# Kernel tuning notes

Hardware: AMD Instinct MI355X
Metric: run time of the kernel (lower is better)

Reference implementation:

```python
"""One inference step of a 4-layer hybrid streaming encoder trunk (chunk-causal, CHUNK = 64).

Layer i uses token mixer (i mod 2): even layers = chunked band attention with a learned,
clipped relative-position bias (own chunk + 8 previous chunks); odd layers = Mamba-2 SSD
(grouped B/C, depthwise causal conv on x/B/C, chunked scan, SiLU gate, grouped RMSNorm).
Every layer is followed by a dense squared-ReLU MLP. Post-norm DeepNorm residuals:
x <- LayerNorm(ALPHA * x + sublayer(x)).

Inputs
  x_prompt    (BATCH, SEQ, D_MODEL)           first SEQ frames of new streams, positions 0..SEQ-1
  x_sample    (DEC_BATCH, DEC_SEQ, D_MODEL)   next frames of running streams, positions PAST_LEN..
  cache_k, cache_v (N_ATT_LAYERS, DEC_BATCH, min(WIN, PAST_LEN), N_HEADS, HEAD_DIM)
              newest K/V rows of the past still inside the 8-chunk left band
  state_ssm   (N_SSM_LAYERS, DEC_BATCH, SSM_HEADS, SSM_HEAD_DIM, D_STATE)  SSD recurrent state
  state_conv  (N_SSM_LAYERS, DEC_BATCH, CONV_WIDTH - 1, CONV_CH)          last x/B/C conv inputs
  then the weights (stacked per mixer type / per layer).

Output tuple
  y_prompt      (BATCH, SEQ, D_MODEL)
  y_sample      (DEC_BATCH, DEC_SEQ, D_MODEL)
  k_prompt      (N_ATT_LAYERS, BATCH, min(WIN, SEQ), N_HEADS, HEAD_DIM)   band K rows left by the prompt
  v_prompt      (N_ATT_LAYERS, BATCH, min(WIN, SEQ), N_HEADS, HEAD_DIM)
  ssm_prompt    (N_SSM_LAYERS, BATCH, SSM_HEADS, SSM_HEAD_DIM, D_STATE)
  conv_prompt   (N_SSM_LAYERS, BATCH, CONV_WIDTH - 1, CONV_CH)
  k_sample      (N_ATT_LAYERS, DEC_BATCH, DEC_SEQ, N_HEADS, HEAD_DIM)     new K rows of the sample frames
  v_sample      (N_ATT_LAYERS, DEC_BATCH, DEC_SEQ, N_HEADS, HEAD_DIM)
  ssm_sample    (N_SSM_LAYERS, DEC_BATCH, SSM_HEADS, SSM_HEAD_DIM, D_STATE)
  conv_sample   (N_SSM_LAYERS, DEC_BATCH, CONV_WIDTH - 1, CONV_CH)
"""
import math
import jax, jax.numpy as jnp
from jax import lax

D_MODEL = 1024
BATCH = 32
SEQ = 2048
DEPTH = 4
DEC_BATCH = 32
DEC_SEQ = 64
PAST_LEN = 4096

CHUNK = 64
N_LEFT_CHUNKS = 8
WIN = N_LEFT_CHUNKS * CHUNK
BAND = WIN + CHUNK
N_HEADS = 16
HEAD_DIM = D_MODEL // N_HEADS
REL_CLIP = 256
SSM_EXPAND = 2
D_INNER = SSM_EXPAND * D_MODEL
SSM_HEAD_DIM = 64
SSM_HEADS = D_INNER // SSM_HEAD_DIM
SSM_GROUPS = 8
HEADS_PER_GROUP = SSM_HEADS // SSM_GROUPS
D_STATE = 128
CONV_WIDTH = 4
CONV_CH = D_INNER + 2 * SSM_GROUPS * D_STATE
SSD_CHUNK = 64
D_FF = 4 * D_MODEL
N_ATT_LAYERS = (DEPTH + 1) // 2
N_SSM_LAYERS = DEPTH // 2
ALPHA = (2 * DEPTH) ** 0.25
BETA = (8 * DEPTH) ** -0.25
LN_EPS = 1e-5
RMS_EPS = 1e-5
NEG_INF = -1e30


def _layer_norm(x, g, b):
    xf = x.astype(jnp.float32)
    mu = jnp.mean(xf, axis=-1, keepdims=True)
    var = jnp.mean(jnp.square(xf - mu), axis=-1, keepdims=True)
    return ((xf - mu) * lax.rsqrt(var + LN_EPS) * g + b).astype(x.dtype)


def _band_attention(q, k, v, k_past, v_past, rel_table):
    """q,k,v: (B,T,H,Dh) new frames (first new frame is chunk-aligned);
    k_past,v_past: (B,P,H,Dh) newest P <= WIN past rows. Each query chunk attends to
    its own chunk and the 8 previous chunks, plus a per-head clipped relative bias."""
    bsz, t = q.shape[0], q.shape[1]
    p = k_past.shape[1]
    n_chunks = -(-t // CHUNK)
    pad_new = n_chunks * CHUNK - t
    qp = jnp.pad(q, ((0, 0), (0, pad_new), (0, 0), (0, 0)))
    kv_pad = ((0, 0), (WIN - p, pad_new), (0, 0), (0, 0))
    kbuf = jnp.pad(jnp.concatenate([k_past.astype(k.dtype), k], axis=1), kv_pad)
    vbuf = jnp.pad(jnp.concatenate([v_past.astype(v.dtype), v], axis=1), kv_pad)
    j = jnp.arange(BAND)
    r = jnp.arange(CHUNK)
    rel = jnp.clip(WIN + r[:, None] - j[None, :], -REL_CLIP, REL_CLIP) + REL_CLIP
    bias = rel_table[:, rel].astype(jnp.float32)
    scale = HEAD_DIM ** -0.5

    def one_chunk(c):
        start = c * CHUNK
        qc = lax.dynamic_slice_in_dim(qp, start, CHUNK, axis=1)
        kc = lax.dynamic_slice_in_dim(kbuf, start, BAND, axis=1)
        vc = lax.dynamic_slice_in_dim(vbuf, start, BAND, axis=1)
        s = jnp.einsum('bqhd,bkhd->bhqk', qc, kc).astype(jnp.float32) * scale + bias
        kidx = start + j
        valid = (kidx >= WIN - p) & (kidx < WIN + t)
        s = jnp.where(valid, s, NEG_INF)
        w = jax.nn.softmax(s, axis=-1).astype(vc.dtype)
        return jnp.einsum('bhqk,bkhd->bqhd', w, vc)

    out = lax.map(one_chunk, jnp.arange(n_chunks))
    out = jnp.moveaxis(out, 0, 1).reshape(bsz, n_chunks * CHUNK, N_HEADS, HEAD_DIM)
    return out[:, :t]


def _attention_mixer(x, k_past, v_past, w_qkv, rel_table, w_o):
    bsz, t, _ = x.shape
    qkv = (x @ w_qkv).reshape(bsz, t, 3, N_HEADS, HEAD_DIM)
    q, k, v = qkv[:, :, 0], qkv[:, :, 1], qkv[:, :, 2]
    o = _band_attention(q, k, v, k_past, v_past, rel_table)
    return (o.reshape(bsz, t, D_MODEL) @ w_o).astype(x.dtype), k, v


def _ssd_scan(xs, dt, a, bm, cm, h0):
    """Exact per-token SSD recurrence h_t = exp(dt_t a) h_{t-1} + dt_t x_t B_t^T, y_t = h_t C_t,
    evaluated in blocks of SSD_CHUNK. xs (B,T,G,R,P), dt (B,T,G,R), a (G,R),
    bm/cm (B,T,G,N), h0 (B,G,R,P,N). Zero-padded steps (dt = 0) leave the state unchanged."""
    bsz, t = xs.shape[0], xs.shape[1]
    n_chunks = -(-t // SSD_CHUNK)
    pad = n_chunks * SSD_CHUNK - t

    def to_chunks(u):
        u = jnp.pad(u, [(0, 0), (0, pad)] + [(0, 0)] * (u.ndim - 2))
        u = u.reshape((bsz, n_chunks, SSD_CHUNK) + u.shape[2:])
        return jnp.moveaxis(u, 1, 0)

    causal = jnp.tril(jnp.ones((SSD_CHUNK, SSD_CHUNK), dtype=bool))

    def step(h, inp):
        xc, dtc, bc, cc = inp
        cum = jnp.cumsum(dtc * a, axis=1)
        seg = cum[:, :, None] - cum[:, None, :]
        decay = jnp.exp(jnp.where(causal[None, :, :, None, None], seg, -jnp.inf))
        cb = jnp.einsum('btgn,bsgn->btsg', cc, bc)
        y = jnp.einsum('btsg,btsgr,bsgr,bsgrp->btgrp', cb, decay, dtc, xc)
        y = y + jnp.einsum('btgn,bgrpn->btgrp', cc, h) * jnp.exp(cum)[..., None]
        last = cum[:, -1]
        w_in = jnp.exp(last[:, None] - cum) * dtc
        h = h * jnp.exp(last)[..., None, None] + jnp.einsum('bsgn,bsgr,bsgrp->bgrpn', bc, w_in, xc)
        return h, y

    h, ys = lax.scan(step, h0, (to_chunks(xs), to_chunks(dt), to_chunks(bm), to_chunks(cm)))
    y = jnp.moveaxis(ys, 0, 1).reshape((bsz, n_chunks * SSD_CHUNK) + xs.shape[2:])[:, :t]
    return y, h


def _ssm_mixer(x, conv_state, ssm_state, w_in, conv_w, conv_b, dt_bias, a_log, d_skip, norm_w, w_out):
    bsz, t, _ = x.shape
    g, r, p, n = SSM_GROUPS, HEADS_PER_GROUP, SSM_HEAD_DIM, D_STATE
    proj = x @ w_in
    z = proj[..., :D_INNER]
    xbc = proj[..., D_INNER:D_INNER + CONV_CH]
    dt_raw = proj[..., D_INNER + CONV_CH:]
    xpad = jnp.concatenate([conv_state.astype(xbc.dtype), xbc], axis=1)
    conv = conv_b
    for kk in range(CONV_WIDTH):
        conv = conv + xpad[:, kk:kk + t] * conv_w[kk]
    new_conv = xpad[:, -(CONV_WIDTH - 1):]
    xbc = jax.nn.silu(conv)
    xs = xbc[..., :D_INNER].reshape(bsz, t, g, r, p)
    bm = xbc[..., D_INNER:D_INNER + g * n].reshape(bsz, t, g, n)
    cm = xbc[..., D_INNER + g * n:].reshape(bsz, t, g, n)
    dt = jax.nn.softplus((dt_raw + dt_bias).astype(jnp.float32)).reshape(bsz, t, g, r)
    a = -jnp.exp(a_log.astype(jnp.float32)).reshape(g, r)
    h0 = ssm_state.reshape(bsz, g, r, p, n).astype(jnp.float32)
    y, h = _ssd_scan(xs, dt, a, bm, cm, h0)
    y = y + d_skip.reshape(g, r)[..., None] * xs
    y = y.reshape(bsz, t, D_INNER) * jax.nn.silu(z.astype(jnp.float32))
    yg = y.reshape(bsz, t, g, D_INNER // g)
    yg = yg * lax.rsqrt(jnp.mean(jnp.square(yg), axis=-1, keepdims=True) + RMS_EPS)
    y = (yg.reshape(bsz, t, D_INNER) * norm_w).astype(x.dtype)
    return (y @ w_out).astype(x.dtype), new_conv, h.reshape(bsz, SSM_HEADS, SSM_HEAD_DIM, D_STATE)


def _mlp(x, w_up, w_down):
    return (jnp.square(jax.nn.relu(x @ w_up)) @ w_down).astype(x.dtype)


def setup_inputs(seed: int = 0) -> dict:
    key = jax.random.key(seed)
    ks = jax.random.split(key, 24)
    att_cache = min(WIN, PAST_LEN)

    def nrm(k, shape, s):
        return jax.random.normal(k, shape, jnp.float32) * s

    dt0 = jnp.exp(jax.random.uniform(ks[12], (N_SSM_LAYERS, SSM_HEADS), jnp.float32,
                                     math.log(1e-3), math.log(1e-1)))
    return {
        'x_prompt': nrm(ks[0], (BATCH, SEQ, D_MODEL), 1.0),
        'x_sample': nrm(ks[1], (DEC_BATCH, DEC_SEQ, D_MODEL), 1.0),
        'cache_k': nrm(ks[2], (N_ATT_LAYERS, DEC_BATCH, att_cache, N_HEADS, HEAD_DIM), 1.0),
        'cache_v': nrm(ks[3], (N_ATT_LAYERS, DEC_BATCH, att_cache, N_HEADS, HEAD_DIM), 1.0),
        'state_ssm': nrm(ks[4], (N_SSM_LAYERS, DEC_BATCH, SSM_HEADS, SSM_HEAD_DIM, D_STATE), 0.1),
        'state_conv': nrm(ks[5], (N_SSM_LAYERS, DEC_BATCH, CONV_WIDTH - 1, CONV_CH), 1.0),
        'w_qkv': nrm(ks[6], (N_ATT_LAYERS, D_MODEL, 3 * D_MODEL), D_MODEL ** -0.5),
        'rel_bias': nrm(ks[7], (N_ATT_LAYERS, N_HEADS, 2 * REL_CLIP + 1), 0.5),
        'w_attn_out': nrm(ks[8], (N_ATT_LAYERS, D_MODEL, D_MODEL), BETA * D_MODEL ** -0.5),
        'w_ssm_in': nrm(ks[9], (N_SSM_LAYERS, D_MODEL, D_INNER + CONV_CH + SSM_HEADS), D_MODEL ** -0.5),
        'conv_w': nrm(ks[10], (N_SSM_LAYERS, CONV_WIDTH, CONV_CH), CONV_WIDTH ** -0.5),
        'conv_b': nrm(ks[11], (N_SSM_LAYERS, CONV_CH), 0.02),
        'dt_bias': dt0 + jnp.log(-jnp.expm1(-dt0)),
        'a_log': jnp.log(jax.random.uniform(ks[13], (N_SSM_LAYERS, SSM_HEADS), jnp.float32, 1.0, 16.0)),
        'd_skip': 1.0 + nrm(ks[14], (N_SSM_LAYERS, SSM_HEADS), 0.1),
        'ssm_norm_w': 1.0 + nrm(ks[15], (N_SSM_LAYERS, D_INNER), 0.05),
        'w_ssm_out': nrm(ks[16], (N_SSM_LAYERS, D_INNER, D_MODEL), BETA * D_INNER ** -0.5),
        'ln_mix_g': 1.0 + nrm(ks[17], (DEPTH, D_MODEL), 0.05),
        'ln_mix_b': nrm(ks[18], (DEPTH, D_MODEL), 0.02),
        'w_ff_up': nrm(ks[19], (DEPTH, D_MODEL, D_FF), D_MODEL ** -0.5),
        'w_ff_down': nrm(ks[20], (DEPTH, D_FF, D_MODEL), BETA * D_FF ** -0.5),
        'ln_ff_g': 1.0 + nrm(ks[21], (DEPTH, D_MODEL), 0.05),
        'ln_ff_b': nrm(ks[22], (DEPTH, D_MODEL), 0.02),
    }


def reference(x_prompt, x_sample, cache_k, cache_v, state_ssm, state_conv,
              w_qkv, rel_bias, w_attn_out, w_ssm_in, conv_w, conv_b, dt_bias, a_log,
              d_skip, ssm_norm_w, w_ssm_out, ln_mix_g, ln_mix_b, w_ff_up, w_ff_down,
              ln_ff_g, ln_ff_b):
    bp = x_prompt.shape[0]
    keep = min(WIN, x_prompt.shape[1])
    xp, xs = x_prompt, x_sample
    kp_l, vp_l, ks_l, vs_l = [], [], [], []
    hp_l, cp_l, hs_l, cs_l = [], [], [], []
    for i in range(DEPTH):
        if i % 2 == 0:
            li = i // 2
            empty = jnp.zeros((bp, 0, N_HEADS, HEAD_DIM), xp.dtype)
            mp, kp, vp = _attention_mixer(xp, empty, empty, w_qkv[li], rel_bias[li], w_attn_out[li])
            ms, ksm, vsm = _attention_mixer(xs, cache_k[li], cache_v[li], w_qkv[li], rel_bias[li], w_attn_out[li])
            kp_l.append(kp[:, -keep:]); vp_l.append(vp[:, -keep:])
            ks_l.append(ksm); vs_l.append(vsm)
        else:
            li = i // 2
            args = (w_ssm_in[li], conv_w[li], conv_b[li], dt_bias[li], a_log[li], d_skip[li],
                    ssm_norm_w[li], w_ssm_out[li])
            conv0 = jnp.zeros((bp, CONV_WIDTH - 1, CONV_CH), xp.dtype)
            h00 = jnp.zeros((bp, SSM_HEADS, SSM_HEAD_DIM, D_STATE), jnp.float32)
            mp, cp, hp = _ssm_mixer(xp, conv0, h00, *args)
            ms, csm, hsm = _ssm_mixer(xs, state_conv[li], state_ssm[li], *args)
            hp_l.append(hp); cp_l.append(cp)
            hs_l.append(hsm); cs_l.append(csm)
        xp = _layer_norm(ALPHA * xp + mp, ln_mix_g[i], ln_mix_b[i])
        xs = _layer_norm(ALPHA * xs + ms, ln_mix_g[i], ln_mix_b[i])
        xp = _layer_norm(ALPHA * xp + _mlp(xp, w_ff_up[i], w_ff_down[i]), ln_ff_g[i], ln_ff_b[i])
        xs = _layer_norm(ALPHA * xs + _mlp(xs, w_ff_up[i], w_ff_down[i]), ln_ff_g[i], ln_ff_b[i])
    k_prompt = jnp.stack(kp_l)
    v_prompt = jnp.stack(vp_l)
    ssm_prompt = jnp.stack(hp_l)
    conv_prompt = jnp.stack(cp_l)
    k_sample = jnp.stack(ks_l)
    v_sample = jnp.stack(vs_l)
    ssm_sample = jnp.stack(hs_l)
    conv_sample = jnp.stack(cs_l)
    return (xp, xs, k_prompt, v_prompt, ssm_prompt, conv_prompt,
            k_sample, v_sample, ssm_sample, conv_sample)
```

## Files before the change

kernel.hip:

```cpp
#include <hip/hip_runtime.h>
#include <hip/hip_cooperative_groups.h>
#include <cstdio>
#include <cstdint>
namespace cg = cooperative_groups;
namespace pg8 {
#define PG8_LAS __attribute__((address_space(3)))
typedef unsigned short bf16_t;
typedef short bf16x8 __attribute__((ext_vector_type(8)));
typedef float f32x4 __attribute__((ext_vector_type(4)));
typedef unsigned u32x4 __attribute__((ext_vector_type(4)));
constexpr int BM = 256, BK = 64, HALF = 128, HTB = HALF * BK * 2  , STAGE_BYTES = 8 * HTB, NXCD = 8, WGM = 8;

__host__ __device__ __forceinline__ int lds_byte(int r, int c) { const int st = (r >> 4) * 2 + (c >> 5), rr = r & 15, cc = c & 31, ob = rr * 64 + cc * 2; return st * 1024 + (ob ^ (((ob >> 9) & 1) << 5)); }
__host__ __device__ __forceinline__ void stage_rc(int b, int& R, int& C) { const int st = b / 1024, sb = b % 1024, swz = sb ^ (((sb >> 9) & 1) << 5); R = (st >> 1) * 16 + swz / 64; C = (st & 1) * 32 + (swz % 64) / 2; }
__host__ __device__ __forceinline__ int perm32(int rho) { const int n = rho >> 4, i = rho & 15; return 8 * (i >> 2) + 4 * n + (i & 3); }

struct Unit { int pm, pn; };
struct Gemm { const bf16_t* A; const bf16_t* Bt; int M, N, K, lda; };

struct StaticOrder {
    int nM, nN, nwg, G, c;
    __host__ __device__ void init(int M, int N, int G_, int c_) { nM = M / BM; nN = N / BM; nwg = nM * nN; G = G_; c = c_; }
    __host__ __device__ bool next(int i, Unit& u) const {
        const long L = (long)i * G + c; if (L >= nwg) return false;
        int wgid = (int)L; { const int q = nwg / NXCD, r = nwg % NXCD, xcd = wgid % NXCD, off = wgid / NXCD; wgid = (xcd < r ? xcd * (q + 1) : r * (q + 1) + (xcd - r) * q) + off; }
        const int nig = WGM * nN, gid = wgid / nig, fm = gid * WGM, gsz = (nM - fm) < WGM ? (nM - fm) : WGM;
        u.pm = fm + ((wgid % nig) % gsz); u.pn = (wgid % nig) / gsz; return true;
    }
    __device__ __forceinline__ void a_ready(const Unit&) const {}
    __device__ __forceinline__ void done(const Unit&) const {}
};

__device__ __forceinline__ unsigned cvt_pk_bf16(float lo, float hi) { unsigned r; asm volatile("v_cvt_pk_bf16_f32 %0, %1, %2" : "=v"(r) : "v"(lo), "v"(hi)); return r; }
typedef float f32x2 __attribute__((ext_vector_type(2)));
template <class Epi, class Sched, bool ALIGN_EPI = false, bool SP2 = false>
__device__ __forceinline__ void gemm_phase(PG8_LAS unsigned char* lds, const Gemm g, const Sched& S, const Epi& E) {
    int tid_ = threadIdx.x; asm volatile("" : "+v"(tid_));
    const int tid = tid_, wid = __builtin_amdgcn_readfirstlane(tid >> 6), lane = tid & 63, wr = wid >> 2, wc = wid & 3, fr = lane & 15, fq = lane >> 4;
    const int K = g.K, nt = K / BK;
    unsigned voffA[2], voffB[2];
#pragma unroll
    for (int i = 0; i < 2; ++i) { int R, C; stage_rc(tid * 16 + i * 8192, R, C); const int Rb = Epi::PERM ? ((R & ~31) + perm32(R & 31)) : R;
        voffA[i] = (unsigned)(R * g.lda + C) * 2u; voffB[i] = (unsigned)(Rb * K + C) * 2u; }
    const size_t kstep = (size_t)(BK * 2);
    const size_t hstepA = (size_t)HALF * g.lda * 2, hstepB = (size_t)HALF * K * 2;
    const size_t tstepA = 2 * hstepA, tstepB = 2 * hstepB;
    const unsigned ldsw = (unsigned)wid * 1024u;
    const int aoff = lds_byte(wr * 64 + fr, fq * 8), boff = lds_byte(wc * 32 + fr, fq * 8);
#define PG8_SA(b, h) (((b) * 2 + (h)) * HTB)
#define PG8_SB(b, h) ((4 + (b) * 2 + (h)) * HTB)
#define PG8_STAGE(bufoff, gbase, voff) do { _Pragma("unroll") for (int _i = 0; _i < 2; ++_i) \
        __builtin_amdgcn_global_load_lds((const unsigned*)((const char*)(gbase) + (voff)[_i]), (PG8_LAS unsigned*)(lds + (bufoff) + ldsw + _i * 8192), 16, 0, 0); } while (0)
#define PG8_LDA(dst, b, h) do { _Pragma("unroll") for (int m = 0; m < 4; ++m) _Pragma("unroll") for (int k = 0; k < 2; ++k) dst[m][k] = *(const PG8_LAS bf16x8*)(lds + PG8_SA(b, h) + aoff + m * 2048 + k * 1024); } while (0)
#define PG8_LDB(dst, b, h) do { _Pragma("unroll") for (int n = 0; n < 2; ++n) _Pragma("unroll") for (int k = 0; k < 2; ++k) dst[n][k] = *(const PG8_LAS bf16x8*)(lds + PG8_SB(b, h) + boff + n * 2048 + k * 1024); } while (0)
#define PG8_MMA(ai, bj, At, Bt) do { __builtin_amdgcn_s_setprio(1); _Pragma("unroll") for (int m = 0; m < 4; ++m) _Pragma("unroll") for (int n = 0; n < 2; ++n) _Pragma("unroll") for (int k = 0; k < 2; ++k) \
        acc[ai][bj][m][n] = __builtin_amdgcn_mfma_f32_16x16x32_bf16(Bt[n][k], At[m][k], acc[ai][bj][m][n], 0, 0, 0); __builtin_amdgcn_s_setprio(0); } while (0)
#define PG8_WAIT_V(n) asm volatile("s_waitcnt vmcnt(" #n ")" ::: "memory")
#define PG8_WAIT_L(n) asm volatile("s_waitcnt lgkmcnt(" #n ")" ::: "memory")
#define PG8_BAR __builtin_amdgcn_s_barrier()
#define PG8_SCHED __builtin_amdgcn_sched_barrier(0)
    Unit cur, nxt; int ui = 0;
    if (!S.next(0, cur)) return;
    f32x4 acc[2][2][4][2];
#pragma unroll
    for (int a = 0; a < 2; ++a)
#pragma unroll
        for (int b = 0; b < 2; ++b)
#pragma unroll
            for (int m = 0; m < 4; ++m)
#pragma unroll
                for (int n = 0; n < 2; ++n) acc[a][b][m][n] = (f32x4){0.f, 0.f, 0.f, 0.f};
    bf16x8 At[4][2], B0[2][2], B1[2][2];
    const char* cA = (const char*)g.A + (size_t)cur.pm * tstepA; const char* cB = (const char*)g.Bt + (size_t)cur.pn * tstepB;
    S.a_ready(cur);
    if constexpr (SP2) {
        PG8_STAGE(PG8_SB(0, 0), cB, voffB); PG8_STAGE(PG8_SB(0, 1), cB + hstepB, voffB); PG8_STAGE(PG8_SA(0, 0), cA, voffA); PG8_STAGE(PG8_SA(0, 1), cA + hstepA, voffA);
        if (wr == 1) PG8_BAR;
        PG8_WAIT_V(2); PG8_BAR;
        PG8_STAGE(PG8_SB(1, 0), cB + kstep, voffB); PG8_STAGE(PG8_SA(1, 0), cA + kstep, voffA); PG8_STAGE(PG8_SB(1, 1), cB + hstepB + kstep, voffB);
        PG8_WAIT_V(6); PG8_BAR;
    } else {
        PG8_STAGE(PG8_SB(0, 0), cB, voffB); PG8_STAGE(PG8_SA(0, 0), cA, voffA); PG8_STAGE(PG8_SB(0, 1), cB + hstepB, voffB); PG8_STAGE(PG8_SA(0, 1), cA + hstepA, voffA);
        if (wr == 1) PG8_BAR;
        PG8_WAIT_V(4); PG8_BAR;
        PG8_STAGE(PG8_SB(1, 0), cB + kstep, voffB); PG8_STAGE(PG8_SA(1, 0), cA + kstep, voffA); PG8_STAGE(PG8_SB(1, 1), cB + hstepB + kstep, voffB);
        PG8_WAIT_V(6); PG8_BAR;
    }
    for (;;) {
        const bool has_next = S.next(ui + 1, nxt);
        const char* nA = has_next ? (const char*)g.A + (size_t)nxt.pm * tstepA : cA; const char* nB = has_next ? (const char*)g.Bt + (size_t)nxt.pn * tstepB : cB;
        for (int t = 0; t < nt; t += 2) {
            const bool last = (t == nt - 2);
            const char* a1 = cA + (size_t)(t + 1) * kstep;
            const char* a2 = last ? nA : cA + (size_t)(t + 2) * kstep; const char* b2 = last ? nB : cB + (size_t)(t + 2) * kstep;
            const char* a3 = a2 + kstep; const char* b3 = b2 + kstep;
            if (last && has_next) S.a_ready(nxt);
            if constexpr (SP2) {
            PG8_LDB(B0, 0, 0); PG8_LDB(B1, 0, 1); PG8_SCHED; PG8_LDA(At, 0, 0); PG8_STAGE(PG8_SA(1, 1), a1 + hstepA, voffA);
            PG8_WAIT_V(8); PG8_WAIT_L(0); PG8_BAR; PG8_MMA(0, 0, At, B0); PG8_MMA(0, 1, At, B1); PG8_BAR; PG8_SCHED;
            PG8_LDA(At, 0, 1); PG8_STAGE(PG8_SB(0, 0), b2, voffB); PG8_STAGE(PG8_SB(0, 1), b2 + hstepB, voffB); PG8_STAGE(PG8_SA(0, 0), a2, voffA);
            PG8_WAIT_V(8); PG8_WAIT_L(0); PG8_BAR; PG8_MMA(1, 0, At, B0); PG8_MMA(1, 1, At, B1); PG8_BAR; PG8_SCHED;
            PG8_LDB(B0, 1, 0); PG8_LDB(B1, 1, 1); PG8_SCHED; PG8_LDA(At, 1, 0); PG8_STAGE(PG8_SA(0, 1), a2 + hstepA, voffA);
            PG8_WAIT_V(8); PG8_WAIT_L(0); PG8_BAR; PG8_MMA(0, 0, At, B0); PG8_MMA(0, 1, At, B1); PG8_BAR; PG8_SCHED;
            PG8_LDA(At, 1, 1); PG8_STAGE(PG8_SB(1, 0), b3, voffB); PG8_STAGE(PG8_SB(1, 1), b3 + hstepB, voffB); PG8_STAGE(PG8_SA(1, 0), a3, voffA);
            PG8_WAIT_V(8); PG8_WAIT_L(0); PG8_BAR; PG8_MMA(1, 0, At, B0); PG8_MMA(1, 1, At, B1); PG8_BAR; PG8_SCHED;
            } else {
            PG8_LDB(B0, 0, 0); PG8_SCHED; PG8_LDA(At, 0, 0); PG8_STAGE(PG8_SA(1, 1), a1 + hstepA, voffA);
            PG8_WAIT_L(8); PG8_BAR; PG8_WAIT_L(0); PG8_MMA(0, 0, At, B0); PG8_BAR; PG8_SCHED;
            PG8_LDB(B1, 0, 1); PG8_STAGE(PG8_SB(0, 0), b2, voffB);
            PG8_BAR; PG8_WAIT_L(0); PG8_MMA(0, 1, At, B1); PG8_BAR;
            PG8_LDA(At, 0, 1); PG8_STAGE(PG8_SA(0, 0), a2, voffA);
            PG8_BAR; PG8_WAIT_L(0); PG8_MMA(1, 0, At, B0); PG8_BAR; PG8_SCHED;
            PG8_STAGE(PG8_SB(0, 1), b2 + hstepB, voffB);
            PG8_WAIT_V(6); PG8_BAR; PG8_MMA(1, 1, At, B1); PG8_BAR;
            PG8_LDB(B0, 1, 0); PG8_SCHED; PG8_LDA(At, 1, 0); PG8_STAGE(PG8_SA(0, 1), a2 + hstepA, voffA);
            PG8_WAIT_L(8); PG8_BAR; PG8_WAIT_L(0); PG8_MMA(0, 0, At, B0); PG8_BAR; PG8_SCHED;
            PG8_LDB(B1, 1, 1); PG8_STAGE(PG8_SB(1, 0), b3, voffB);
            PG8_BAR; PG8_WAIT_L(0); PG8_MMA(0, 1, At, B1); PG8_BAR;
            PG8_LDA(At, 1, 1); PG8_STAGE(PG8_SA(1, 0), a3, voffA);
            PG8_BAR; PG8_WAIT_L(0); PG8_MMA(1, 0, At, B0); PG8_BAR; PG8_SCHED;
            PG8_STAGE(PG8_SB(1, 1), b3 + hstepB, voffB);
            PG8_WAIT_V(6); PG8_BAR; PG8_MMA(1, 1, At, B1); PG8_BAR;
            }
        }
        if constexpr (ALIGN_EPI) { if (wr == 0) PG8_BAR; }
        if constexpr (!Epi::AFTER_DRAIN) { E(acc, cur, wr, wc, fr, fq); S.done(cur); }
        if (!has_next) break;
#pragma unroll
        for (int a = 0; a < 2; ++a)
#pragma unroll
            for (int b = 0; b < 2; ++b)
#pragma unroll
                for (int m = 0; m < 4; ++m)
#pragma unroll
                    for (int n = 0; n < 2; ++n) acc[a][b][m][n] = (f32x4){0.f, 0.f, 0.f, 0.f};
        cur = nxt; cA = nA; cB = nB; ++ui;
        if constexpr (ALIGN_EPI) { if (wr == 1) PG8_BAR; }
    }
    PG8_WAIT_V(0);
    if constexpr (!ALIGN_EPI) { if (wr == 0) PG8_BAR; }
    PG8_BAR;
    if constexpr (Epi::AFTER_DRAIN) { E.fused(acc, cur, wr, wc, fr, fq, lds, wid, lane); S.done(cur); }
#undef PG8_SA
#undef PG8_SB
#undef PG8_STAGE
#undef PG8_LDA
#undef PG8_LDB
#undef PG8_MMA
#undef PG8_WAIT_V
#undef PG8_WAIT_L
#undef PG8_BAR
#undef PG8_SCHED
}
}
#define LAS __attribute__((address_space(3)))
typedef unsigned short bf16;
typedef float f32x4 __attribute__((ext_vector_type(4)));
typedef float f32x16 __attribute__((ext_vector_type(16)));
typedef short bf16x8 __attribute__((ext_vector_type(8)));
typedef short s16x4 __attribute__((ext_vector_type(4)));
typedef unsigned u32x4 __attribute__((ext_vector_type(4)));
typedef unsigned u32x2 __attribute__((ext_vector_type(2)));
typedef float f32x2_t __attribute__((ext_vector_type(2)));
typedef __bf16 bf16x2_t __attribute__((ext_vector_type(2)));

constexpr int D = 1024, MP = 65536, MS = 2048, M = MP + MS, DFF = 4096;
constexpr int LDP = 6144, NPROJ = 6176, NPROJ_PAD = 6400;
constexpr float ALPHA = 1.6817928305074290f, LN_EPS = 1e-5f, RMS_EPS = 1e-5f, LOG2E = 1.4426950408889634f;
constexpr size_t O_KP = 69206016, O_VP = 102760448, O_HP = 136314880, O_CP = 153092096, O_KS = 153878528, O_VS = 158072832, O_HS = 162267136, O_CS = 179044352;
constexpr size_t MiB = 1u << 20;
constexpr size_t WS_WA = 1 * MiB, WS_WB = 14 * MiB, WS_WUP = 18 * MiB, WS_WDN = 26 * MiB, WS_XB = 34 * MiB, WS_DT = 166 * MiB, WS_BIG = 175 * MiB;
constexpr size_t WS_O = WS_BIG + 396 * MiB, WS_CK = WS_BIG + 528 * MiB, WS_CV = WS_BIG + 560 * MiB, WS_END = WS_BIG + 792 * MiB;
constexpr size_t WS_AUX = WS_END, WS_ST0 = WS_AUX, WS_ST1 = WS_AUX + 2304 * 1024, WS_CSA = WS_AUX + 4608 * 1024, WS_BWA = WS_CSA + 32 * 1024, WS_CSU = WS_CSA + 64 * 1024, WS_BWU = WS_CSA + 80 * 1024, WS_END2 = WS_AUX + 5 * MiB;
constexpr float FXS = 1048576.f, FXI = 1.f / 1048576.f;
typedef long long i64x2_t __attribute__((ext_vector_type(2)));
constexpr int LDS_BYTES = 147456;

__device__ __forceinline__ unsigned pk2(float lo, float hi) { f32x2_t v = {lo, hi}; bf16x2_t b = __builtin_convertvector(v, bf16x2_t); return __builtin_bit_cast(unsigned, b); }
__device__ __forceinline__ float bf2f(unsigned short u) { return __uint_as_float((unsigned)u << 16); }
__device__ __forceinline__ float bflo(unsigned u) { return __uint_as_float(u << 16); }
__device__ __forceinline__ float bfhi(unsigned u) { return __uint_as_float(u & 0xffff0000u); }
__device__ __forceinline__ float fexp2(float x) { return __builtin_amdgcn_exp2f(x); }
__device__ __forceinline__ float frcp(float x) { return __builtin_amdgcn_rcpf(x); }
__device__ __forceinline__ float silu_f(float v) { return v * frcp(1.0f + fexp2(-v * LOG2E)); }
__device__ __forceinline__ int crow(int r, int hi) { return (r & 3) + 8 * (r >> 2) + 4 * hi; }
__device__ __forceinline__ bf16x8 pack8(const f32x16& x, int s) {
    u32x4 p; p.x = pk2(x[8 * s], x[8 * s + 1]); p.y = pk2(x[8 * s + 2], x[8 * s + 3]); p.z = pk2(x[8 * s + 4], x[8 * s + 5]); p.w = pk2(x[8 * s + 6], x[8 * s + 7]);
    return __builtin_bit_cast(bf16x8, p);
}
#define MFMA32(a, b, c) __builtin_amdgcn_mfma_f32_32x32x16_bf16((a), (b), (c), 0, 0, 0)
__device__ __forceinline__ float wave_sum(float v) {
#pragma unroll
    for (int o = 1; o < 64; o <<= 1) v += __shfl_xor(v, o);
    return v;
}

namespace pg8 {
struct RowNorm {
    const float* st; const float* cs; const float* bw;
    float mu[2][4], rs[2][4]; f32x4 c[2][2], b[2][2];
    __device__ __forceinline__ void load(const Unit& u, int wr, int wc, int fr, int fq) {
        if (!st) return;
#pragma unroll
        for (int ai = 0; ai < 2; ++ai)
#pragma unroll
            for (int m = 0; m < 4; ++m) { const float* sp = st + 8 * (unsigned)(u.pm * BM + ai * HALF + wr * 64 + m * 16 + fr); const f32x4 pa = *(const f32x4*)sp, pb = *(const f32x4*)(sp + 4);
                const float mean = ((pa[0] + pa[2]) + (pb[0] + pb[2])) * (1.f / 1024.f), var = ((pa[1] + pa[3]) + (pb[1] + pb[3])) * (1.f / 1024.f) - mean * mean; mu[ai][m] = mean; rs[ai][m] = 1.0f / sqrtf(var + LN_EPS); }
        const int cb = u.pn * BM + wc * 32 + 8 * fq;
#pragma unroll
        for (int bj = 0; bj < 2; ++bj)
#pragma unroll
            for (int n = 0; n < 2; ++n) { c[bj][n] = *(const f32x4*)(cs + cb + bj * HALF + 4 * n); b[bj][n] = *(const f32x4*)(bw + cb + bj * HALF + 4 * n); }
    }
    __device__ __forceinline__ f32x4 apply(const f32x4 a, int ai, int m, int bj, int n) const { return st ? (a - c[bj][n] * mu[ai][m]) * rs[ai][m] + b[bj][n] : a; }
};
struct EpiQKV {
    static constexpr bool PERM = true, AFTER_DRAIN = false;
    bf16_t* QKV; float* out; int li; const float* st; const float* cs; const float* bw;
    __device__ __forceinline__ void operator()(const f32x4 (&acc)[2][2][4][2], const Unit& u, int wr, int wc, int fr, int fq) const {
        asm volatile("" : "+v"(fr));
        RowNorm rn; rn.st = st; rn.cs = cs; rn.bw = bw; rn.load(u, wr, wc, fr, fq);
        float* fdst = nullptr;
        if (u.pn >= 4) {
            const bool isv = u.pn >= 8;
            if (u.pm < 256) { const int b = u.pm >> 3, tt = u.pm & 7; if (tt >= 6) fdst = out + (isv ? O_VP : O_KP) + ((size_t)(li * 32 + b) * 512 + (size_t)(tt - 6) * 256) * 1024; }
            else fdst = out + (isv ? O_VS : O_KS) + ((size_t)li * 2048 + (size_t)(u.pm - 256) * 256) * 1024;
        }
        const int col0 = u.pn * BM + wc * 32 + 8 * fq, colk = (u.pn & 3) * BM + wc * 32 + 8 * fq;
#pragma unroll
        for (int ai = 0; ai < 2; ++ai)
#pragma unroll
            for (int m = 0; m < 4; ++m) { const int rl = ai * HALF + wr * 64 + m * 16 + fr; bf16_t* rowp = QKV + (unsigned)((u.pm * BM + rl) * 3072 + col0);
#pragma unroll
                for (int bj = 0; bj < 2; ++bj) { const f32x4 v0 = rn.apply(acc[ai][bj][m][0], ai, m, bj, 0), v1 = rn.apply(acc[ai][bj][m][1], ai, m, bj, 1);
                    u32x4 w; w.x = pk2(v0[0], v0[1]); w.y = pk2(v0[2], v0[3]); w.z = pk2(v1[0], v1[1]); w.w = pk2(v1[2], v1[3]);
                    *(u32x4*)(rowp + bj * HALF) = w;
                    if (fdst) { float* fp = fdst + (unsigned)(rl * 1024 + colk + bj * HALF); *(f32x4*)fp = v0; *(f32x4*)(fp + 4) = v1; } }
                asm volatile("" ::: "memory"); }
    }
};
struct EpiBf16Plain {
    static constexpr bool PERM = true, AFTER_DRAIN = false;
    bf16_t* O; int ldc; int relu2; const float* st; const float* cs; const float* bw;
    __device__ __forceinline__ void operator()(const f32x4 (&acc)[2][2][4][2], const Unit& u, int wr, int wc, int fr, int fq) const {
        asm volatile("" : "+v"(fr));
        RowNorm rn; rn.st = st; rn.cs = cs; rn.bw = bw; rn.load(u, wr, wc, fr, fq);
        const int col0 = u.pn * BM + wc * 32 + 8 * fq;
#pragma unroll
        for (int ai = 0; ai < 2; ++ai)
#pragma unroll
            for (int m = 0; m < 4; ++m) { const int rl = ai * HALF + wr * 64 + m * 16 + fr; bf16_t* rowp = O + (unsigned)((u.pm * BM + rl) * ldc + col0);
#pragma unroll
                for (int bj = 0; bj < 2; ++bj) { f32x4 v0 = rn.apply(acc[ai][bj][m][0], ai, m, bj, 0), v1 = rn.apply(acc[ai][bj][m][1], ai, m, bj, 1);
                    if (relu2) { v0 = __builtin_elementwise_max(v0, (f32x4){0.f, 0.f, 0.f, 0.f}); v1 = __builtin_elementwise_max(v1, (f32x4){0.f, 0.f, 0.f, 0.f}); v0 = v0 * v0; v1 = v1 * v1; }
                    u32x4 w; w.x = pk2(v0[0], v0[1]); w.y = pk2(v0[2], v0[3]); w.z = pk2(v1[0], v1[1]); w.w = pk2(v1[2], v1[3]);
                    *(u32x4*)(rowp + bj * HALF) = w; } }
    }
};
struct EpiSsmIn {
    static constexpr bool PERM = true, AFTER_DRAIN = false;
    bf16_t* P; float* DT; const float* st; const float* cs; const float* bw;
    __device__ __forceinline__ void operator()(const f32x4 (&acc)[2][2][4][2], const Unit& u, int wr, int wc, int fr, int fq) const {
        asm volatile("" : "+v"(fr));
        RowNorm rn; rn.st = st; rn.cs = cs; rn.bw = bw; rn.load(u, wr, wc, fr, fq);
        if (u.pn < 24) {
            const int col0 = u.pn * BM + wc * 32 + 8 * fq;
#pragma unroll
            for (int ai = 0; ai < 2; ++ai)
#pragma unroll
                for (int m = 0; m < 4; ++m) { const int rl = ai * HALF + wr * 64 + m * 16 + fr; bf16_t* rowp = P + (unsigned)((u.pm * BM + rl) * LDP + col0);
#pragma unroll
                    for (int bj = 0; bj < 2; ++bj) { const f32x4 v0 = rn.apply(acc[ai][bj][m][0], ai, m, bj, 0), v1 = rn.apply(acc[ai][bj][m][1], ai, m, bj, 1);
                        u32x4 w; w.x = pk2(v0[0], v0[1]); w.y = pk2(v0[2], v0[3]); w.z = pk2(v1[0], v1[1]); w.w = pk2(v1[2], v1[3]);
                        *(u32x4*)(rowp + bj * HALF) = w; }
                    asm volatile("" ::: "memory"); }
        } else if (wc == 0) {
#pragma unroll
            for (int ai = 0; ai < 2; ++ai)
#pragma unroll
                for (int m = 0; m < 4; ++m) { const int rl = ai * HALF + wr * 64 + m * 16 + fr; float* fp = DT + (unsigned)((u.pm * BM + rl) * 32 + 8 * fq);
                    *(f32x4*)fp = rn.apply(acc[ai][0][m][0], ai, m, 0, 0); *(f32x4*)(fp + 4) = rn.apply(acc[ai][0][m][1], ai, m, 0, 1); }
        }
    }
};
struct EpiResid {
    static constexpr bool PERM = true, AFTER_DRAIN = false;
    bf16_t* XB; const float* st_in; const float* gin; const float* bin; float* st_out; PG8_LAS float* P;
    static constexpr int DEPTH = 1;
    __device__ __forceinline__ void operator()(const f32x4 (&acc)[2][2][4][2], const Unit& u, int wr, int wc, int fr, int fq) const {
        asm volatile("" : "+v"(fr));
        const int col0 = u.pn * BM + wc * 32 + 8 * fq;
        const unsigned rowb0 = (unsigned)(u.pm * BM + wr * 64 + fr);
        u32x4 xv[DEPTH + 1][2]; f32x4 pa[DEPTH + 1], pb[DEPTH + 1];
#define RES_LOAD(q_) do { const unsigned row_ = rowb0 + (unsigned)((((q_) >> 2) * HALF) + ((q_) & 3) * 16); const bf16_t* rp_ = XB + row_ * D + col0; \
            xv[(q_) % (DEPTH + 1)][0] = *(const u32x4*)rp_; xv[(q_) % (DEPTH + 1)][1] = *(const u32x4*)(rp_ + HALF); \
            if (st_in) { pa[(q_) % (DEPTH + 1)] = *(const f32x4*)(st_in + 8 * row_); pb[(q_) % (DEPTH + 1)] = *(const f32x4*)(st_in + 8 * row_ + 4); } } while (0)
#pragma unroll
        for (int q = 0; q < DEPTH; ++q) RES_LOAD(q);
#pragma unroll
        for (int q = 0; q < 8; ++q) {
            const int ai = q >> 2, m = q & 3, sl = q % (DEPTH + 1);
            if (q + DEPTH < 8) RES_LOAD(q + DEPTH);
            f32x4 gq[2][2], bq[2][2];
            if (st_in) { int c_ = col0; asm volatile("" : "+v"(c_));
#pragma unroll
                for (int bj = 0; bj < 2; ++bj) { gq[bj][0] = *(const f32x4*)(gin + c_ + bj * HALF); gq[bj][1] = *(const f32x4*)(gin + c_ + bj * HALF + 4); bq[bj][0] = *(const f32x4*)(bin + c_ + bj * HALF); bq[bj][1] = *(const f32x4*)(bin + c_ + bj * HALF + 4); } }
            asm volatile("" ::: "memory");
            const unsigned row = rowb0 + (unsigned)(ai * HALF + m * 16);
            bf16_t* rowb = XB + row * D + col0;
            float mean = 0.f, rstd = 1.f;
            if (st_in) { mean = ((pa[sl][0] + pa[sl][2]) + (pb[sl][0] + pb[sl][2])) * (1.f / 1024.f); rstd = 1.0f / sqrtf(((pa[sl][1] + pa[sl][3]) + (pb[sl][1] + pb[sl][3])) * (1.f / 1024.f) - mean * mean + LN_EPS); }
            float s1 = 0.f, s2 = 0.f;
#pragma unroll
            for (int bj = 0; bj < 2; ++bj) {
                const u32x4 xw = xv[sl][bj];
                f32x4 x0 = (f32x4){bflo(xw.x), bfhi(xw.x), bflo(xw.y), bfhi(xw.y)}, x1 = (f32x4){bflo(xw.z), bfhi(xw.z), bflo(xw.w), bfhi(xw.w)};
                if (st_in) { x0 = (x0 - mean) * rstd * gq[bj][0] + bq[bj][0]; x1 = (x1 - mean) * rstd * gq[bj][1] + bq[bj][1]; }
                const f32x4 v0 = x0 * ALPHA + acc[ai][bj][m][0], v1 = x1 * ALPHA + acc[ai][bj][m][1];
                u32x4 w; w.x = pk2(v0[0], v0[1]); w.y = pk2(v0[2], v0[3]); w.z = pk2(v1[0], v1[1]); w.w = pk2(v1[2], v1[3]); *(u32x4*)(rowb + bj * HALF) = w;
                s1 += ((v0[0] + v0[1]) + (v0[2] + v0[3])) + ((v1[0] + v1[1]) + (v1[2] + v1[3]));
                s2 += ((v0[0] * v0[0] + v0[1] * v0[1]) + (v0[2] * v0[2] + v0[3] * v0[3])) + ((v1[0] * v1[0] + v1[1] * v1[1]) + (v1[2] * v1[2] + v1[3] * v1[3])); }
            s1 += __shfl_xor(s1, 16); s2 += __shfl_xor(s2, 16); s1 += __shfl_xor(s1, 32); s2 += __shfl_xor(s2, 32);
            if (fq == 0) *(PG8_LAS f32x2_t*)(P + ((ai * HALF + wr * 64 + m * 16 + fr) * 4 + wc) * 2) = (f32x2_t){s1, s2};
        }
#undef RES_LOAD
        asm volatile("s_waitcnt lgkmcnt(0)" ::: "memory"); __builtin_amdgcn_s_barrier(); asm volatile("" ::: "memory");
        const int tid = (wr * 4 + wc) * 64 + fq * 16 + fr;
        if (tid < 256) { const f32x4 qa = *(const PG8_LAS f32x4*)(P + tid * 8), qb = *(const PG8_LAS f32x4*)(P + tid * 8 + 4);
            *(f32x2_t*)(st_out + 8 * (unsigned)(u.pm * BM + tid) + 2 * u.pn) = (f32x2_t){(qa[0] + qa[2]) + (qb[0] + qb[2]), (qa[1] + qa[3]) + (qb[1] + qb[3])}; }
    }
};
}
#define XB_TMO      128
#define XB_XCNT(j)  (256  + 64 * (j))
#define XB_XSUB(j)  (1280 + 64 * (j))
#define XB_XGEN(j)  (2304 + 64 * (j))
#define XB_TOP      3328
#define XB_TOPGEN   3392
#define XCD_BAR_WORDS 3456
#define XB_SPIN_CAP (1u << 18)

__device__ __forceinline__ unsigned xb_ld(unsigned* p)              { return __hip_atomic_load(p, __ATOMIC_RELAXED, __HIP_MEMORY_SCOPE_AGENT); }
__device__ __forceinline__ unsigned xb_add(unsigned* p, unsigned v) { return __hip_atomic_fetch_add(p, v, __ATOMIC_RELAXED, __HIP_MEMORY_SCOPE_AGENT); }
__device__ __forceinline__ unsigned xb_xcc_id() { return (unsigned)__builtin_amdgcn_s_getreg((3 << 11) | 20) & 0xFu; }
#define XB_SPIN(cond, bar) do { unsigned _sp = 0; while (cond) { __builtin_amdgcn_s_sleep(1); \
    if ((++_sp & 255u) == 0u) { if (xb_ld(&(bar)[XB_TMO])) break; if (_sp > XB_SPIN_CAP) { atomicAdd(&(bar)[XB_TMO], 1u); break; } } } } while (0)

struct XcdBarrier {
    unsigned* bar; unsigned x;
    volatile LAS unsigned* st;
};

__device__ __forceinline__ XcdBarrier xcd_barrier_post(unsigned* bar, volatile LAS unsigned* st) {
    XcdBarrier b; b.bar = bar; b.x = xb_xcc_id(); b.st = st;
    if (threadIdx.x == 0) (void)xb_add(&bar[XB_XCNT(b.x)], 1u);
    return b;
}
__device__ __forceinline__ void xcd_barrier_complete(unsigned* bar, unsigned x, unsigned& nloc, unsigned& nx) {
    const unsigned G = gridDim.x * gridDim.y * gridDim.z;
    unsigned sum, cnt, mine, sp = 0u;
    for (;;) {
        sum = 0u; cnt = 0u; mine = 0u;
#pragma unroll
        for (unsigned j = 0; j < 16; ++j) { const unsigned c = xb_ld(&bar[XB_XCNT(j)]); sum += c; cnt += (c > 0u) ? 1u : 0u; mine = (j == x) ? c : mine; }
        if (sum == G) break;
        __builtin_amdgcn_s_sleep(1);
        if ((++sp & 255u) == 0u) { if (xb_ld(&bar[XB_TMO])) break; if (sp > XB_SPIN_CAP) { atomicAdd(&bar[XB_TMO], 1u); break; } }
    }
    nloc = mine > 0u ? mine : 1u; nx = cnt > 0u ? cnt : 1u;
}

__device__ __forceinline__ void xcd_barrier(const XcdBarrier& b) {
    asm volatile("s_waitcnt vmcnt(0)" ::: "memory");
    __syncthreads();
    if (threadIdx.x == 0) {
        unsigned* bar = b.bar;
        __builtin_amdgcn_s_waitcnt(0);
        unsigned nloc = b.st[0], nx = b.st[1];
        if (nloc == 0u) { xcd_barrier_complete(bar, b.x, nloc, nx); b.st[0] = nloc; b.st[1] = nx; }
        const unsigned old = xb_add(&bar[XB_XSUB(b.x)], 1u);
        const unsigned gen = old / nloc;
        if (old + 1u == (gen + 1u) * nloc) {
            __builtin_amdgcn_fence(__ATOMIC_RELEASE, "agent");
            asm volatile("s_waitcnt vmcnt(0)" ::: "memory");
            const unsigned og = xb_add(&bar[XB_TOP], 1u);
            const unsigned tg = og / nx;
            if (og + 1u == (tg + 1u) * nx) xb_add(&bar[XB_TOPGEN], 1u);
            else XB_SPIN(xb_ld(&bar[XB_TOPGEN]) == tg, bar);
            __builtin_amdgcn_fence(__ATOMIC_ACQUIRE, "agent");
            xb_add(&bar[XB_XGEN(b.x)], 1u);
            asm volatile("s_waitcnt vmcnt(0)" ::: "memory");
        } else {
            XB_SPIN(xb_ld(&bar[XB_XGEN(b.x)]) == gen, bar);
            __builtin_amdgcn_fence(__ATOMIC_ACQUIRE, "agent");
            asm volatile("s_waitcnt vmcnt(0)" ::: "memory");
        }
    }
    __syncthreads();
}

struct Args { const float* in[25]; int ph_lo, ph_hi; };
#define AIN(k) (a.in[(k) + z])
struct Frame { unsigned char* lds; int tid, lane, wave, G, bid; };

__device__ __forceinline__ void transpose_item(const float* W, int K, int N, bf16* WT, float* scr, int item, int lane) {
    const int nblk = N / 32, kb = item / nblk, nb = item % nblk, k0 = 64 * kb, n0 = 32 * nb;
#pragma unroll 8
    for (int i = 0; i < 32; ++i) { const int kk = 2 * i + (lane >> 5); scr[kk * 33 + (lane & 31)] = W[(size_t)(k0 + kk) * N + n0 + (lane & 31)]; }
    asm volatile("s_waitcnt lgkmcnt(0)" ::: "memory");
    const int c = lane & 7;
#pragma unroll
    for (int j = 0; j < 4; ++j) { const int n = (lane >> 3) + 8 * j; const float* s = scr + (8 * c) * 33 + n;
        u32x4 o; o.x = pk2(s[0 * 33], s[1 * 33]); o.y = pk2(s[2 * 33], s[3 * 33]); o.z = pk2(s[4 * 33], s[5 * 33]); o.w = pk2(s[6 * 33], s[7 * 33]);
        *(u32x4*)(WT + (size_t)(n0 + n) * K + k0 + 8 * c) = o; }
    asm volatile("s_waitcnt lgkmcnt(0)" ::: "memory");
}
__device__ __forceinline__ void transpose_fold_item(const float* W, int K, int N, bf16* WT, const float* g, const float* b, float* cs, float* bw, float* scr, int nb, int lane) {
    const int n0 = 32 * nb; float csp = 0.f, bwp = 0.f;
    for (int k0 = 0; k0 < K; k0 += 64) {
#pragma unroll 8
        for (int i = 0; i < 32; ++i) { const int kk = 2 * i + (lane >> 5); const float w = W[(size_t)(k0 + kk) * N + n0 + (lane & 31)];
            const float wg = w * g[k0 + kk]; const float wr = bflo(pk2(wg, 0.f) & 0xffffu); scr[kk * 33 + (lane & 31)] = wr; csp += wr; bwp += w * b[k0 + kk]; }
        asm volatile("s_waitcnt lgkmcnt(0)" ::: "memory");
        const int c = lane & 7;
#pragma unroll
        for (int j = 0; j < 4; ++j) { const int n = (lane >> 3) + 8 * j; const float* s = scr + (8 * c) * 33 + n;
            u32x4 o; o.x = pk2(s[0 * 33], s[1 * 33]); o.y = pk2(s[2 * 33], s[3 * 33]); o.z = pk2(s[4 * 33], s[5 * 33]); o.w = pk2(s[6 * 33], s[7 * 33]);
            *(u32x4*)(WT + (size_t)(n0 + n) * K + k0 + 8 * c) = o; }
        asm volatile("s_waitcnt lgkmcnt(0)" ::: "memory");
    }
    csp += __shfl_xor(csp, 32); bwp += __shfl_xor(bwp, 32);
    if (lane < 32) { cs[n0 + lane] = csp; bw[n0 + lane] = bwp; }
}
__device__ __forceinline__ void cvt_stream(const float* src, bf16* dst, size_t n, size_t gtid, size_t gthreads) {
    for (size_t i = gtid * 8; i < n; i += gthreads * 8) { const f32x4 a = *(const f32x4*)(src + i), b = *(const f32x4*)(src + i + 4);
        u32x4 o; o.x = pk2(a[0], a[1]); o.y = pk2(a[2], a[3]); o.z = pk2(b[0], b[1]); o.w = pk2(b[2], b[3]); *(u32x4*)(dst + i) = o; }
}
__device__ __forceinline__ void convert_phase(const Frame& F, const Args& a, int z, int L) {
    unsigned char* ws = (unsigned char*)AIN(24); float* outp = (float*)AIN(23); const int li = L >> 1; const bool ssm = (L & 1);
    float* scr = (float*)(F.lds + F.wave * 16384);
    const int gw = F.bid * 8 + F.wave, NGW = F.G * 8;
    const float* Wa = ssm ? AIN(9) + (size_t)li * D * NPROJ : AIN(6) + (size_t)li * D * 3072; const int Na = ssm ? NPROJ : 3072;
    const float* Wb = ssm ? AIN(16) + (size_t)li * 2048 * D : AIN(8) + (size_t)li * D * D; const int Kb = ssm ? 2048 : D;
    const float* Wu = AIN(19) + (size_t)L * D * DFF; const float* Wd = AIN(20) + (size_t)L * DFF * D;
    const bool foldA = (L > 0);
    const float* gA = AIN(21) + (L - 1) * D; const float* bA = AIN(22) + (L - 1) * D;
    const float* gU = AIN(17) + L * D; const float* bU = AIN(18) + L * D;
    const int Ia = foldA ? Na / 32 : (D / 64) * (Na / 32), Ib = (Kb / 64) * (D / 32), Iu = DFF / 32, Id = (DFF / 64) * (D / 32);
    const int NIT = Ia + Ib + Iu + Id;
    for (int it = gw; it < NIT; it += NGW) {
        int r = it;
        if (r < Iu) { transpose_fold_item(Wu, D, DFF, (bf16*)(ws + WS_WUP), gU, bU, (float*)(ws + WS_CSU), (float*)(ws + WS_BWU), scr, r, F.lane); continue; } r -= Iu;
        if (r < Ia) { if (foldA) transpose_fold_item(Wa, D, Na, (bf16*)(ws + WS_WA), gA, bA, (float*)(ws + WS_CSA), (float*)(ws + WS_BWA), scr, r, F.lane);
                      else transpose_item(Wa, D, Na, (bf16*)(ws + WS_WA), scr, r, F.lane); continue; } r -= Ia;
        if (r < Ib) { transpose_item(Wb, Kb, D, (bf16*)(ws + WS_WB), scr, r, F.lane); continue; } r -= Ib;
        transpose_item(Wd, DFF, D, (bf16*)(ws + WS_WDN), scr, r, F.lane);
    }
    const size_t gtid = (size_t)F.bid * 512 + F.tid, gth = (size_t)F.G * 512;
    if (!ssm) {
        cvt_stream(AIN(2) + (size_t)li * 32 * 512 * 1024, (bf16*)(ws + WS_CK), (size_t)32 * 512 * 1024, gtid, gth);
        cvt_stream(AIN(3) + (size_t)li * 32 * 512 * 1024, (bf16*)(ws + WS_CV), (size_t)32 * 512 * 1024, gtid, gth);
    }
    if (L == 0) {
        const size_t n = (size_t)M * D, np = (size_t)MP * D;
        bf16* XB = (bf16*)(ws + WS_XB);
        for (size_t i = gtid * 8; i < n; i += gth * 8) { const float* src = i < np ? AIN(0) + i : AIN(1) + (i - np);
            const f32x4 x0 = *(const f32x4*)src, x1 = *(const f32x4*)(src + 4);
            u32x4 o; o.x = pk2(x0[0], x0[1]); o.y = pk2(x0[2], x0[3]); o.z = pk2(x1[0], x1[1]); o.w = pk2(x1[2], x1[3]); *(u32x4*)(XB + i) = o; }
    }
}
__device__ __forceinline__ void ln_phase(const Frame& F, float* X, const bf16* XB, const float* g, const float* b) {
    const int gw = F.bid * 8 + F.wave, NGW = F.G * 8;
    f32x4 gv[4], bv[4];
#pragma unroll
    for (int j = 0; j < 4; ++j) { gv[j] = *(const f32x4*)(g + 4 * F.lane + 256 * j); bv[j] = *(const f32x4*)(b + 4 * F.lane + 256 * j); }
    for (int m = gw; m < M; m += NGW) {
        f32x4* xr = (f32x4*)(X + (size_t)m * D) + F.lane;
        const u32x2* xb = (const u32x2*)(XB + (size_t)m * D) + F.lane;
        f32x4 v[4]; float s = 0.f;
#pragma unroll
        for (int j = 0; j < 4; ++j) { const u32x2 w = xb[64 * j]; v[j] = (f32x4){bflo(w.x), bfhi(w.x), bflo(w.y), bfhi(w.y)}; s += (v[j][0] + v[j][1]) + (v[j][2] + v[j][3]); }
        const float mean = wave_sum(s) * (1.f / D); float s2 = 0.f;
#pragma unroll
        for (int j = 0; j < 4; ++j) { v[j] = v[j] - mean; s2 += (v[j][0] * v[j][0] + v[j][1] * v[j][1]) + (v[j][2] * v[j][2] + v[j][3] * v[j][3]); }
        const float rstd = 1.f / sqrtf(wave_sum(s2) * (1.f / D) + LN_EPS);
#pragma unroll
        for (int j = 0; j < 4; ++j) xr[64 * j] = v[j] * rstd * gv[j] + bv[j];
    }
}

__device__ __forceinline__ void attn_phase(const Frame& F, const float* relb, const bf16* QKV, const bf16* CK, const bf16* CV, bf16* O) {
    float* tbl = (float*)F.lds;
    for (int i = F.tid; i < 16 * 513; i += 512) tbl[i] = relb[i] * LOG2E;
    __syncthreads();
    unsigned char* vt = F.lds + 36864 + F.wave * 9216;
    const int lane = F.lane, l31 = lane & 31, hh = lane >> 5;
    const int i16 = lane & 15, q4 = i16 >> 2, p4 = i16 & 3, dblk = (lane >> 4) & 1;
    const int gw = F.bid * 8 + F.wave, NGW = F.G * 8;
    constexpr int NITEM = (32 * 32 + 32) * 32;
    constexpr float C2 = 0.125f * LOG2E;
    for (int it = gw; it < NITEM; it += NGW) {
        const bool smp = it >= 32768;
        const int r = smp ? it - 32768 : it;
        const int qh = r & 1, h = (r >> 1) & 15, c = smp ? 0 : (r >> 5) & 31, b = smp ? (r >> 5) : (r >> 10);
        const size_t qrow0 = smp ? (size_t)MP + b * 64 + 32 * qh : (size_t)b * 2048 + 64 * c + 32 * qh;
        bf16x8 qf[4];
#pragma unroll
        for (int ks = 0; ks < 4; ++ks) qf[ks] = *(const bf16x8*)(QKV + (qrow0 + l31) * 3072 + h * 64 + 16 * ks + 8 * hh);
        f32x16 o0, o1;
#pragma unroll
        for (int i = 0; i < 16; ++i) { o0[i] = 0.f; o1[i] = 0.f; }
        float mrun = -1e30f, lsum = 0.f;
        const float* tb = tbl + h * 513;
        const float cbias = tb[512];
        const int jb0 = smp ? 0 : (c >= 8 ? 0 : 8 - c);
        for (int jb = jb0; jb <= 8; ++jb) {
            const bf16 *Kp, *Vp; int pitch;
            if (!smp) { Kp = QKV + ((size_t)b * 2048 + 64 * (c - 8 + jb)) * 3072 + 1024 + h * 64; Vp = Kp + 1024; pitch = 3072; }
            else if (jb < 8) { Kp = CK + ((size_t)b * 512 + 64 * jb) * 1024 + h * 64; Vp = CV + ((size_t)b * 512 + 64 * jb) * 1024 + h * 64; pitch = 1024; }
            else { Kp = QKV + ((size_t)MP + b * 64) * 3072 + 1024 + h * 64; Vp = Kp + 1024; pitch = 3072; }
            bf16x8 kf[2][4], vr[8];
#pragma unroll
            for (int rb = 0; rb < 2; ++rb)
#pragma unroll
                for (int ks = 0; ks < 4; ++ks) kf[rb][ks] = *(const bf16x8*)(Kp + (size_t)(32 * rb + l31) * pitch + 16 * ks + 8 * hh);
#pragma unroll
            for (int i = 0; i < 8; ++i) vr[i] = *(const bf16x8*)(Vp + (size_t)(8 * i + (lane >> 3)) * pitch + 8 * (lane & 7));
            asm volatile("" ::: "memory");
#pragma unroll
            for (int i = 0; i < 8; ++i) *(bf16x8*)(vt + ((8 * i + (lane >> 3)) * 72 + 8 * (lane & 7)) * 2) = vr[i];
            asm volatile("" ::: "memory");
            f32x16 s0, s1;
#pragma unroll
            for (int i = 0; i < 16; ++i) { s0[i] = 0.f; s1[i] = 0.f; }
#pragma unroll
            for (int ks = 0; ks < 4; ++ks) { s0 = MFMA32(kf[0][ks], qf[ks], s0); s1 = MFMA32(kf[1][ks], qf[ks], s1); }
            if (jb <= 3) {
#pragma unroll
                for (int i = 0; i < 16; ++i) { s0[i] = s0[i] * C2 + cbias; s1[i] = s1[i] * C2 + cbias; }
            } else {
                const int dbase = 64 * (8 - jb) + 32 * qh + l31 + 256;
#pragma unroll
                for (int i = 0; i < 16; ++i) { const int k0 = crow(i, hh); int i0 = dbase - k0, i1 = dbase - k0 - 32; i0 = i0 > 512 ? 512 : i0; i1 = i1 > 512 ? 512 : i1;
                    s0[i] = s0[i] * C2 + tb[i0]; s1[i] = s1[i] * C2 + tb[i1]; }
            }
            float mx = s0[0];
#pragma unroll
            for (int i = 1; i < 16; ++i) mx = fmaxf(mx, s0[i]);
#pragma unroll
            for (int i = 0; i < 16; ++i) mx = fmaxf(mx, s1[i]);
            mx = fmaxf(mx, __shfl_xor(mx, 32));
            const float mnew = fmaxf(mrun, mx), alpha = fexp2(mrun - mnew);
            mrun = mnew;
            float ps = 0.f;
#pragma unroll
            for (int i = 0; i < 16; ++i) { s0[i] = fexp2(s0[i] - mnew); s1[i] = fexp2(s1[i] - mnew); ps += s0[i] + s1[i]; }
            lsum = lsum * alpha + ps;
#pragma unroll
            for (int i = 0; i < 16; ++i) { o0[i] *= alpha; o1[i] *= alpha; }
#pragma unroll
            for (int rb = 0; rb < 2; ++rb)
#pragma unroll
                for (int s2 = 0; s2 < 2; ++s2) {
                    const bf16x8 pf = pack8(rb ? s1 : s0, s2);
                    const int k0 = 32 * rb + 16 * s2 + 4 * hh + q4;
#pragma unroll
                    for (int db = 0; db < 2; ++db) {
                        const int cb = 32 * db + 16 * dblk + 4 * p4;
                        const s16x4 lo = __builtin_amdgcn_ds_read_tr16_b64_v4i16((LAS s16x4*)(vt + (k0 * 72 + cb) * 2));
                        const s16x4 hi = __builtin_amdgcn_ds_read_tr16_b64_v4i16((LAS s16x4*)(vt + ((k0 + 8) * 72 + cb) * 2));
                        const bf16x8 va = __builtin_shufflevector(lo, hi, 0, 1, 2, 3, 4, 5, 6, 7);
                        if (db == 0) o0 = MFMA32(va, pf, o0); else o1 = MFMA32(va, pf, o1);
                    }
                }
            asm volatile("" ::: "memory");
        }
        const float inv = 1.0f / (lsum + __shfl_xor(lsum, 32));
        bf16* orow = O + (qrow0 + l31) * D + h * 64 + 4 * hh;
#pragma unroll
        for (int i4 = 0; i4 < 4; ++i4) {
            u32x2 w0; w0.x = pk2(o0[4 * i4] * inv, o0[4 * i4 + 1] * inv); w0.y = pk2(o0[4 * i4 + 2] * inv, o0[4 * i4 + 3] * inv); *(u32x2*)(orow + 8 * i4) = w0;
            u32x2 w1; w1.x = pk2(o1[4 * i4] * inv, o1[4 * i4 + 1] * inv); w1.y = pk2(o1[4 * i4 + 2] * inv, o1[4 * i4 + 3] * inv); *(u32x2*)(orow + 32 + 8 * i4) = w1;
        }
    }
}
constexpr int SX_XT = 0, SX_XWT = 36864, SX_BT = 73728, SX_BS = 92160, SX_CS = 109568, SX_DT = 126976, SX_CUM = SX_DT + 1024, SX_WIN = SX_DT + 2048, SX_PART = SX_DT + 3072;
__device__ __forceinline__ void ssd_phase(const Frame& F, const Args& a, int z, int li, bf16* PROJ, const float* DT, bf16* dryXB) {
    float* outp = (float*)AIN(23);
    unsigned char* lds = F.lds;
    bf16* Xt = (bf16*)(lds + SX_XT); bf16* Xwt = (bf16*)(lds + SX_XWT); bf16* Bt = (bf16*)(lds + SX_BT); bf16* Bs = (bf16*)(lds + SX_BS); bf16* Cs = (bf16*)(lds + SX_CS);
    float* dts = (float*)(lds + SX_DT); float* cums = (float*)(lds + SX_CUM); float* wins = (float*)(lds + SX_WIN); float* part = (float*)(lds + SX_PART);
    const int tid = F.tid, lane = F.lane, wave = F.wave, l31 = lane & 31, hh = lane >> 5;
    const int r = wave >> 1, half = wave & 1;
    const float* conv_w = AIN(10) + (size_t)li * 4 * 4096; const float* conv_b = AIN(11) + (size_t)li * 4096;
    const float* dt_bias = AIN(12) + li * 32; const float* a_log = AIN(13) + li * 32; const float* d_skip = AIN(14) + li * 32; const float* norm_w = AIN(15) + (size_t)li * 2048;
    for (int item = F.bid; item < 512; item += F.G) {
        const bool smp = item >= 256; const int bg = item & 255, b = bg >> 3, g = bg & 7;
        const size_t row0 = smp ? (size_t)MP + b * 64 : (size_t)b * 2048; const int nchunks = smp ? 1 : 32;
        const int hglob = g * 4 + r;
        const float Dr = d_skip[hglob];
        f32x16 hT[4];
        const size_t hoff = (((size_t)(li * 32 + b) * 32 + hglob) * 64 + 32 * half + l31) * 128 + 4 * hh;
        if (smp) { const float* hs = AIN(4) + hoff;
#pragma unroll
            for (int nb = 0; nb < 4; ++nb)
#pragma unroll
                for (int i4 = 0; i4 < 4; ++i4) { const f32x4 v = *(const f32x4*)(hs + 32 * nb + 8 * i4); hT[nb][4 * i4] = v[0]; hT[nb][4 * i4 + 1] = v[1]; hT[nb][4 * i4 + 2] = v[2]; hT[nb][4 * i4 + 3] = v[3]; }
        } else {
#pragma unroll
            for (int nb = 0; nb < 4; ++nb)
#pragma unroll
                for (int i = 0; i < 16; ++i) hT[nb][i] = 0.f;
        }
        float dt_pf = (tid < 256) ? DT[(row0 + lane) * 32 + g * 4 + wave] : 0.f;
#pragma unroll 1
        for (int c = 0; c < nchunks; ++c) {
            const size_t rowc = row0 + 64 * c;
            int lane_ = F.lane; asm volatile("" : "+v"(lane_));
            const int lane = lane_, l31 = lane & 31, hh = lane >> 5, tid = wave * 64 + lane;
            const int role = lane < 32 ? 0 : (lane < 48 ? 1 : 2);
            const int chbase = role == 0 ? g * 256 + 8 * lane : (role == 1 ? 2048 + g * 128 + 8 * (lane - 32) : 3072 + g * 128 + 8 * (lane - 48));
            if (tid < 256) {
                const int hr = g * 4 + wave;
                const float raw = dt_pf + dt_bias[hr];
                if (c + 1 < nchunks) dt_pf = DT[(rowc + 64 + lane) * 32 + hr];
                const float dt = raw > 20.f ? raw : log1pf(__expf(raw));
                const float am = -__expf(a_log[hr]) * LOG2E;
                float v = dt * am;
#pragma unroll
                for (int o = 1; o < 64; o <<= 1) { const float n = __shfl_up(v, o); if (lane >= o) v += n; }
                const float last = __shfl(v, 63);
                dts[wave * 64 + lane] = dt; cums[wave * 64 + lane] = v; wins[wave * 64 + lane] = fexp2(last - v) * dt;
            }
            __syncthreads();
            {
                const bf16* src = PROJ + 2048 + chbase;
                u32x4 raw[11];
#pragma unroll
                for (int i = 0; i < 11; ++i) {
                    const int rr = 8 * wave - 3 + i;
                    if (rr >= 0 || c > 0) raw[i] = *(const u32x4*)(src + (size_t)((long)rowc + rr) * LDP);
                    else if (!smp) raw[i] = (u32x4){0u, 0u, 0u, 0u};
                    else { const float* sc = AIN(5) + ((size_t)(li * 32 + b) * 3 + (3 + rr)) * 4096 + chbase; const f32x4 s0 = *(const f32x4*)sc, s1 = *(const f32x4*)(sc + 4);
                        raw[i] = (u32x4){pk2(s0[0], s0[1]), pk2(s0[2], s0[3]), pk2(s1[0], s1[1]), pk2(s1[2], s1[3])}; }
                }
                if (c == nchunks - 1 && wave == 7) {
                    float* co = outp + (smp ? O_CS : O_CP) + ((size_t)(li * 32 + b) * 3) * 4096 + chbase;
#pragma unroll
                    for (int k = 0; k < 3; ++k) { const u32x4 rw = raw[8 + k];
                        *(f32x4*)(co + k * 4096) = (f32x4){bflo(rw.x), bfhi(rw.x), bflo(rw.y), bfhi(rw.y)}; *(f32x4*)(co + k * 4096 + 4) = (f32x4){bflo(rw.z), bfhi(rw.z), bflo(rw.w), bfhi(rw.w)}; }
                }
                float win8[8];
                { const float* wp = wins + (lane < 32 ? (lane >> 3) : 0) * 64 + 8 * wave;
                  const f32x4 wa = *(const f32x4*)wp, wb = *(const f32x4*)(wp + 4);
                  win8[0] = wa[0]; win8[1] = wa[1]; win8[2] = wa[2]; win8[3] = wa[3]; win8[4] = wb[0]; win8[5] = wb[1]; win8[6] = wb[2]; win8[7] = wb[3]; }
#pragma unroll
                for (int hb = 0; hb < 2; ++hb) {
                    f32x4 wv[4], bvv;
#pragma unroll
                    for (int k = 0; k < 4; ++k) wv[k] = *(const f32x4*)(conv_w + k * 4096 + chbase + 4 * hb);
                    bvv = *(const f32x4*)(conv_b + chbase + 4 * hb);
                    unsigned pc[4][4];
#pragma unroll
                    for (int e4 = 0; e4 < 4; ++e4) {
                        const int e = 4 * hb + e4;
                        float xv[11];
#pragma unroll
                        for (int i = 0; i < 11; ++i) { const unsigned wd = raw[i][e >> 1]; xv[i] = (e & 1) ? bfhi(wd) : bflo(wd); }
                        const float w0 = wv[0][e4], w1 = wv[1][e4], w2 = wv[2][e4], w3 = wv[3][e4], bb = bvv[e4];
                        float o[8];
#pragma unroll
                        for (int j = 0; j < 8; ++j) o[j] = silu_f(bb + w0 * xv[j] + w1 * xv[j + 1] + w2 * xv[j + 2] + w3 * xv[j + 3]);
#pragma unroll
                        for (int j2 = 0; j2 < 4; ++j2) pc[e4][j2] = pk2(o[2 * j2], o[2 * j2 + 1]);
                        if (role == 0) {
                            *(u32x4*)(Xt + (8 * lane + e) * 72 + 8 * wave) = (u32x4){pc[e4][0], pc[e4][1], pc[e4][2], pc[e4][3]};
                            *(u32x4*)(Xwt + (8 * lane + e) * 72 + 8 * wave) = (u32x4){pk2(o[0] * win8[0], o[1] * win8[1]), pk2(o[2] * win8[2], o[3] * win8[3]), pk2(o[4] * win8[4], o[5] * win8[5]), pk2(o[6] * win8[6], o[7] * win8[7])};
                        } else if (role == 1) {
                            *(u32x4*)(Bt + (8 * (lane - 32) + e) * 72 + 8 * wave) = (u32x4){pc[e4][0], pc[e4][1], pc[e4][2], pc[e4][3]};
                        }
                    }
                    if (role != 0) {
                        bf16* dst = (role == 1 ? Bs + 8 * (lane - 32) : Cs + 8 * (lane - 48)) + (8 * wave) * 136 + 4 * hb;
#pragma unroll
                        for (int j2 = 0; j2 < 4; ++j2) {
                            u32x2 lo, hi;
                            lo.x = __builtin_amdgcn_perm(pc[1][j2], pc[0][j2], 0x05040100u); hi.x = __builtin_amdgcn_perm(pc[1][j2], pc[0][j2], 0x07060302u);
                            lo.y = __builtin_amdgcn_perm(pc[3][j2], pc[2][j2], 0x05040100u); hi.y = __builtin_amdgcn_perm(pc[3][j2], pc[2][j2], 0x07060302u);
                            *(u32x2*)(dst + (2 * j2) * 136) = lo; *(u32x2*)(dst + (2 * j2 + 1) * 136) = hi;
                        }
                    }
                }
            }
            __syncthreads();
            bf16* zr0 = PROJ + (rowc + l31) * LDP + g * 256 + 64 * r + 32 * half + 4 * hh; bf16* zr1 = zr0 + (size_t)32 * LDP;
            u32x2 zp0[4], zp1[4];
#pragma unroll
            for (int i4 = 0; i4 < 4; ++i4) { zp0[i4] = *(const u32x2*)(zr0 + 8 * i4); zp1[i4] = *(const u32x2*)(zr1 + 8 * i4); }
            f32x16 cb00, cb01, cb11;
#pragma unroll
            for (int i = 0; i < 16; ++i) { cb00[i] = 0.f; cb01[i] = 0.f; cb11[i] = 0.f; }
#pragma unroll
            for (int ns = 0; ns < 8; ++ns) {
                const bf16x8 a0 = *(const bf16x8*)(Bs + l31 * 136 + 16 * ns + 8 * hh), a1 = *(const bf16x8*)(Bs + (32 + l31) * 136 + 16 * ns + 8 * hh);
                const bf16x8 c0 = *(const bf16x8*)(Cs + l31 * 136 + 16 * ns + 8 * hh), c1 = *(const bf16x8*)(Cs + (32 + l31) * 136 + 16 * ns + 8 * hh);
                cb00 = MFMA32(a0, c0, cb00); cb01 = MFMA32(a0, c1, cb01); cb11 = MFMA32(a1, c1, cb11);
            }
            const float* cumr = cums + r * 64; const float* dtr = dts + r * 64;
            const float cum_t0 = cumr[l31], cum_t1 = cumr[32 + l31];
#pragma unroll
            for (int i4 = 0; i4 < 4; ++i4) {
                const f32x4 cs0 = *(const f32x4*)(cumr + 8 * i4 + 4 * hh), cs1 = *(const f32x4*)(cumr + 32 + 8 * i4 + 4 * hh);
                const f32x4 ds0 = *(const f32x4*)(dtr + 8 * i4 + 4 * hh), ds1 = *(const f32x4*)(dtr + 32 + 8 * i4 + 4 * hh);
#pragma unroll
                for (int j = 0; j < 4; ++j) { const int i = 4 * i4 + j, s = 8 * i4 + 4 * hh + j;
                    float v00 = cb00[i] * fexp2(fminf(cum_t0 - cs0[j], 0.f)) * ds0[j]; v00 = (s <= l31) ? v00 : 0.f; v00 += (s == l31) ? Dr : 0.f; cb00[i] = v00;
                    cb01[i] = cb01[i] * fexp2(fminf(cum_t1 - cs0[j], 0.f)) * ds0[j];
                    float v11 = cb11[i] * fexp2(fminf(cum_t1 - cs1[j], 0.f)) * ds1[j]; v11 = (s <= l31) ? v11 : 0.f; v11 += (s == l31) ? Dr : 0.f; cb11[i] = v11; }
            }
            f32x16 y0, y1;
#pragma unroll
            for (int i = 0; i < 16; ++i) { y0[i] = 0.f; y1[i] = 0.f; }
#pragma unroll
            for (int nb = 0; nb < 4; ++nb)
#pragma unroll
                for (int s2 = 0; s2 < 2; ++s2) {
                    const bf16x8 ha = pack8(hT[nb], s2);
                    const int n0 = 32 * nb + 16 * s2 + 4 * hh;
                    const s16x4 c0l = *(const s16x4*)(Cs + l31 * 136 + n0), c0h = *(const s16x4*)(Cs + l31 * 136 + n0 + 8);
                    const s16x4 c1l = *(const s16x4*)(Cs + (32 + l31) * 136 + n0), c1h = *(const s16x4*)(Cs + (32 + l31) * 136 + n0 + 8);
                    y0 = MFMA32(ha, __builtin_shufflevector(c0l, c0h, 0, 1, 2, 3, 4, 5, 6, 7), y0);
                    y1 = MFMA32(ha, __builtin_shufflevector(c1l, c1h, 0, 1, 2, 3, 4, 5, 6, 7), y1);
                }
            { const float e0 = fexp2(cum_t0), e1 = fexp2(cum_t1);
#pragma unroll
              for (int i = 0; i < 16; ++i) { y0[i] *= e0; y1[i] *= e1; } }
            { const bf16* xrow = Xt + (64 * r + 32 * half + l31) * 72;
#pragma unroll
              for (int s2 = 0; s2 < 2; ++s2) {
                  const s16x4 x0l = *(const s16x4*)(xrow + 16 * s2 + 4 * hh), x0h = *(const s16x4*)(xrow + 16 * s2 + 4 * hh + 8);
                  const s16x4 x1l = *(const s16x4*)(xrow + 32 + 16 * s2 + 4 * hh), x1h = *(const s16x4*)(xrow + 32 + 16 * s2 + 4 * hh + 8);
                  const bf16x8 xa0 = __builtin_shufflevector(x0l, x0h, 0, 1, 2, 3, 4, 5, 6, 7), xa1 = __builtin_shufflevector(x1l, x1h, 0, 1, 2, 3, 4, 5, 6, 7);
                  y0 = MFMA32(xa0, pack8(cb00, s2), y0);
                  y1 = MFMA32(xa0, pack8(cb01, s2), y1);
                  y1 = MFMA32(xa1, pack8(cb11, s2), y1);
              } }
            {
                float ss0 = 0.f, ss1 = 0.f;
#pragma unroll
                for (int i4 = 0; i4 < 4; ++i4) {
                    const u32x2 z0 = zp0[i4], z1 = zp1[i4];
                    const float za[4] = {bflo(z0.x), bfhi(z0.x), bflo(z0.y), bfhi(z0.y)}, zb[4] = {bflo(z1.x), bfhi(z1.x), bflo(z1.y), bfhi(z1.y)};
#pragma unroll
                    for (int j = 0; j < 4; ++j) { const float v0 = y0[4 * i4 + j] * silu_f(za[j]), v1 = y1[4 * i4 + j] * silu_f(zb[j]); y0[4 * i4 + j] = v0; y1[4 * i4 + j] = v1; ss0 += v0 * v0; ss1 += v1 * v1; }
                }
                ss0 += __shfl_xor(ss0, 32); ss1 += __shfl_xor(ss1, 32);
                if (hh == 0) { part[l31 * 8 + wave] = ss0; part[(32 + l31) * 8 + wave] = ss1; }
                __syncthreads();
                const f32x4 pa = *(const f32x4*)(part + l31 * 8), pb = *(const f32x4*)(part + l31 * 8 + 4), pc = *(const f32x4*)(part + (32 + l31) * 8), pd = *(const f32x4*)(part + (32 + l31) * 8 + 4);
                const float t0 = ((pa[0] + pa[1]) + (pa[2] + pa[3])) + ((pb[0] + pb[1]) + (pb[2] + pb[3])), t1 = ((pc[0] + pc[1]) + (pc[2] + pc[3])) + ((pd[0] + pd[1]) + (pd[2] + pd[3]));
                const float r0 = 1.0f / sqrtf(t0 * (1.f / 256.f) + RMS_EPS), r1 = 1.0f / sqrtf(t1 * (1.f / 256.f) + RMS_EPS);
                const float* nwp = norm_w + g * 256 + 64 * r + 32 * half + 4 * hh;
#pragma unroll
                for (int i4 = 0; i4 < 4; ++i4) { const f32x4 nw = *(const f32x4*)(nwp + 8 * i4);
                    u32x2 w0; w0.x = pk2(y0[4 * i4] * r0 * nw[0], y0[4 * i4 + 1] * r0 * nw[1]); w0.y = pk2(y0[4 * i4 + 2] * r0 * nw[2], y0[4 * i4 + 3] * r0 * nw[3]); if (!dryXB) *(u32x2*)(zr0 + 8 * i4) = w0; else if (g < 4) *(u32x2*)(dryXB + (rowc + l31) * 1024 + g * 256 + 64 * r + 32 * half + 4 * hh + 8 * i4) = w0;
                    u32x2 w1; w1.x = pk2(y1[4 * i4] * r1 * nw[0], y1[4 * i4 + 1] * r1 * nw[1]); w1.y = pk2(y1[4 * i4 + 2] * r1 * nw[2], y1[4 * i4 + 3] * r1 * nw[3]); if (!dryXB) *(u32x2*)(zr1 + 8 * i4) = w1; else if (g < 4) *(u32x2*)(dryXB + (rowc + 32 + l31) * 1024 + g * 256 + 64 * r + 32 * half + 4 * hh + 8 * i4) = w1; }
            }
            { const float dec = fexp2(cumr[63]);
#pragma unroll
              for (int nb = 0; nb < 4; ++nb)
#pragma unroll
                  for (int i = 0; i < 16; ++i) hT[nb][i] *= dec;
              const bf16* xw = Xwt + (64 * r + 32 * half + l31) * 72 + 8 * hh;
#pragma unroll
              for (int ss = 0; ss < 4; ++ss) { const bf16x8 bx = *(const bf16x8*)(xw + 16 * ss);
#pragma unroll
                  for (int nb = 0; nb < 4; ++nb) { const bf16x8 af = *(const bf16x8*)(Bt + (32 * nb + l31) * 72 + 16 * ss + 8 * hh); hT[nb] = MFMA32(af, bx, hT[nb]); } }
            }
            __syncthreads();
        }
        { float* ho = outp + (smp ? O_HS : O_HP) + hoff;
#pragma unroll
          for (int nb = 0; nb < 4; ++nb)
#pragma unroll
              for (int i4 = 0; i4 < 4; ++i4) *(f32x4*)(ho + 32 * nb + 8 * i4) = (f32x4){hT[nb][4 * i4], hT[nb][4 * i4 + 1], hT[nb][4 * i4 + 2], hT[nb][4 * i4 + 3]};
          }
    }
}
__global__ void __launch_bounds__(512, 2) fwd_megakernel(Args a) {
    extern __shared__ __attribute__((aligned(16))) unsigned char lds[];
    cg::grid_group grid = cg::this_grid();
    Frame F; F.lds = lds; F.tid = threadIdx.x; F.lane = F.tid & 63; F.wave = __builtin_amdgcn_readfirstlane(F.tid >> 6); F.G = gridDim.x; F.bid = blockIdx.x;
    PG8_LAS unsigned char* glds = (PG8_LAS unsigned char*)lds;
    {
        int z = 0; asm volatile("" : "+s"(z));
        unsigned* bw = (unsigned*)AIN(24);
        if (blockIdx.x == 0) for (int i = threadIdx.x; i < XCD_BAR_WORDS; i += 512) __hip_atomic_store(bw + i, 0u, __ATOMIC_RELAXED, __HIP_MEMORY_SCOPE_AGENT);
        volatile LAS unsigned* st = (volatile LAS unsigned*)(glds + (LDS_BYTES - 16));
        if (threadIdx.x < 2) st[threadIdx.x] = 0u;
        __syncthreads();
        grid.sync();
        (void)xcd_barrier_post(bw, st);
    }
#ifndef REP_IN
#define REP_IN 1
#endif
#ifndef REP_ATT
#define REP_ATT 1
#endif
#ifndef REP_UP
#define REP_UP 1
#endif
#ifndef REP_CONV
#define REP_CONV 1
#endif
#ifndef REP_SYNC
#define REP_SYNC 1
#endif
    for (int ph = a.ph_lo; ph < a.ph_hi; ++ph) {
      const int sub_ = ph & 7; if (sub_ == 4 || (sub_ == 7 && ph != 31)) continue; const int nrep = sub_ == 0 ? REP_CONV : sub_ == 1 ? REP_IN : (sub_ == 2 && !((ph >> 3) & 1)) ? REP_ATT : sub_ == 5 ? REP_UP : 1;
      for (int rep = 0; rep < nrep; ++rep) {
        { int t_ = threadIdx.x; asm volatile("" : "+v"(t_)); F.tid = t_; F.lane = t_ & 63; F.wave = __builtin_amdgcn_readfirstlane(t_ >> 6); }
        int z = 0; asm volatile("" : "+s"(z));
        unsigned char* ws = (unsigned char*)AIN(24);
        bf16* WA = (bf16*)(ws + WS_WA); bf16* WB = (bf16*)(ws + WS_WB); bf16* WUP = (bf16*)(ws + WS_WUP); bf16* WDN = (bf16*)(ws + WS_WDN);
        bf16* XB = (bf16*)(ws + WS_XB); float* DT = (float*)(ws + WS_DT); bf16* BIG = (bf16*)(ws + WS_BIG);
        bf16* OB = (bf16*)(ws + WS_O); bf16* CK = (bf16*)(ws + WS_CK); bf16* CV = (bf16*)(ws + WS_CV);
        float* X = (float*)AIN(23);
        float* ST0 = (float*)(ws + WS_ST0); float* ST1 = (float*)(ws + WS_ST1);
        const int L = ph >> 3, sub = ph & 7, li = L >> 1; const bool ssm = (L & 1);
        if (sub == 0) {
#ifndef NO_CONV
 convert_phase(F, a, z, L);
#endif
 }
        else if (sub == 1) {
#if !defined(ONLY_SUB) || ONLY_SUB == 1
            pg8::StaticOrder S;
            if (!ssm) { pg8::Gemm g{XB, WA, M, 3072, D, D}; S.init(M, 3072, F.G, F.bid); pg8::EpiQKV E{BIG, X, li, L > 0 ? ST0 : (const float*)nullptr, (const float*)(ws + WS_CSA), (const float*)(ws + WS_BWA)};
                pg8::gemm_phase<pg8::EpiQKV, pg8::StaticOrder, true, true>(glds, g, S, E); }
            else { pg8::Gemm g{XB, WA, M, NPROJ_PAD, D, D}; S.init(M, NPROJ_PAD, F.G, F.bid); pg8::EpiSsmIn E{BIG, DT, ST0, (const float*)(ws + WS_CSA), (const float*)(ws + WS_BWA)};
                pg8::gemm_phase<pg8::EpiSsmIn, pg8::StaticOrder, true, true>(glds, g, S, E); }
#endif
        } else if (sub == 2) {
#ifndef NO_ATTN
            if (!ssm) attn_phase(F, AIN(7) + (size_t)li * 16 * 513, BIG, CK, CV, OB);
#endif
#ifndef NO_SSD
#ifdef PROBE_SSD
            if (ssm) for (int pass = 0; pass < 2; ++pass) { ssd_phase(F, a, z, li, BIG, DT, pass == 0 ? XB : nullptr);
                if (pass == 0) { XcdBarrier xb_; xb_.bar = (unsigned*)AIN(24); xb_.x = xb_xcc_id(); xb_.st = (volatile LAS unsigned*)(glds + (LDS_BYTES - 16)); xcd_barrier(xb_); } }
#else
            if (ssm) ssd_phase(F, a, z, li, BIG, DT, nullptr);
#endif
#endif
        } else if (sub == 3) {
#if !defined(ONLY_SUB) || ONLY_SUB == 3
            pg8::StaticOrder S; S.init(M, D, F.G, F.bid); pg8::EpiResid E{XB, L > 0 ? ST0 : (const float*)nullptr, AIN(21) + (L > 0 ? L - 1 : 0) * D, AIN(22) + (L > 0 ? L - 1 : 0) * D, ST1, (PG8_LAS float*)(glds + 131072)};
            if (!ssm) { pg8::Gemm g{OB, WB, M, D, D, D}; pg8::gemm_phase<pg8::EpiResid, pg8::StaticOrder, true, true>(glds, g, S, E); }
            else { pg8::Gemm g{BIG, WB, M, D, 2048, LDP}; pg8::gemm_phase<pg8::EpiResid, pg8::StaticOrder, true, true>(glds, g, S, E); }
#endif
        } else if (sub == 4) ln_phase(F, X, XB, AIN(17) + L * D, AIN(18) + L * D);
        else if (sub == 5) {
#if !defined(ONLY_SUB) || ONLY_SUB == 5
 pg8::Gemm g{XB, WUP, M, DFF, D, D}; pg8::StaticOrder S; S.init(M, DFF, F.G, F.bid); pg8::EpiBf16Plain E{BIG, DFF, 1, ST1, (const float*)(ws + WS_CSU), (const float*)(ws + WS_BWU)};
            pg8::gemm_phase<pg8::EpiBf16Plain, pg8::StaticOrder, true, true>(glds, g, S, E);
#endif
 }
        else if (sub == 6) {
#if !defined(ONLY_SUB) || ONLY_SUB == 6
 pg8::Gemm g{BIG, WDN, M, D, DFF, DFF}; pg8::StaticOrder S; S.init(M, D, F.G, F.bid);
#ifdef PROBE_DN
            { pg8::EpiBf16Plain E0{(bf16*)(ws + WS_CK), D, 0, (const float*)nullptr, (const float*)nullptr, (const float*)nullptr};
              pg8::gemm_phase<pg8::EpiBf16Plain, pg8::StaticOrder, true, true>(glds, g, S, E0);
              XcdBarrier xb_; xb_.bar = (unsigned*)AIN(24); xb_.x = xb_xcc_id(); xb_.st = (volatile LAS unsigned*)(glds + (LDS_BYTES - 16)); xcd_barrier(xb_); }
#endif
 pg8::EpiResid E{XB, ST1, AIN(17) + L * D, AIN(18) + L * D, ST0, (PG8_LAS float*)(glds + 131072)};
            pg8::gemm_phase<pg8::EpiResid, pg8::StaticOrder, true, true>(glds, g, S, E);
#endif
 }
        else ln_phase(F, X, XB, AIN(21) + L * D, AIN(22) + L * D);
        if (ph + 1 < a.ph_hi || rep + 1 < nrep) { for (int s_ = 0; s_ < REP_SYNC; ++s_) { XcdBarrier xb_; xb_.bar = (unsigned*)AIN(24); xb_.x = xb_xcc_id(); xb_.st = (volatile LAS unsigned*)(glds + (LDS_BYTES - 16)); xcd_barrier(xb_); } }
      }
    }
}

extern "C" void kernel_launch(void* const* d_in, const int* in_sizes, int n_in, void* d_out, int out_size, void* d_ws, size_t ws_size, hipStream_t stream) {
    static int grid = 0;
    if (grid == 0) {
        if (n_in != 23 || ws_size < WS_END2) { fprintf(stderr, "kernel_launch: need 23 inputs and %zu bytes of workspace, got %d and %zu\n", (size_t)WS_END2, n_in, ws_size); grid = -1; return; }
        int dev = 0, cus = 0, per_cu = 0;
        hipGetDevice(&dev); hipDeviceGetAttribute(&cus, hipDeviceAttributeMultiprocessorCount, dev);
        if (hipFuncSetAttribute((const void*)fwd_megakernel, hipFuncAttributeMaxDynamicSharedMemorySize, LDS_BYTES) != hipSuccess) { fprintf(stderr, "kernel_launch: hipFuncSetAttribute failed\n"); grid = -1; return; }
        if (hipOccupancyMaxActiveBlocksPerMultiprocessor(&per_cu, (const void*)fwd_megakernel, 512, LDS_BYTES) != hipSuccess || per_cu < 1) per_cu = 1;
        (void)hipGetLastError();
        grid = cus * per_cu;
    }
    if (grid < 0) return;
    Args a{};
    for (int i = 0; i < 23; ++i) a.in[i] = (const float*)d_in[i];
    a.in[23] = (const float*)d_out; a.in[24] = (const float*)d_ws; a.ph_lo = 0; a.ph_hi = 32;
    void* args[] = {&a};
    hipError_t e = hipLaunchCooperativeKernel((const void*)fwd_megakernel, dim3(grid), dim3(512), args, LDS_BYTES, stream);
    if (e != hipSuccess) fprintf(stderr, "cooperative launch failed: %s (grid %d)\n", hipGetErrorString(e), grid);
}
```

Baseline: 11.26 ms.

## Prefetch row-norm stats, cache mean/rstd, and double-buffer attention K/V loads

The GEMM epilogues now prefetch per-row partial LayerNorm sums before the main loop. One lane per row computes mean/rstd, shares them through LDS, and writes them to a workspace buffer. The residual epilogue then reads those cached mean/rstd values instead of recomputing them from the partial sums, and its load pipeline is simplified to batch four rows at a time. The band attention loop also loads the next K/V block into registers while the current one is processed. The cost is more register pressure, an extra LDS barrier in the epilogue, and more workspace.

```diff
diff --git a/kernel.hip b/kernel.hip
--- a/kernel.hip
+++ b/kernel.hip
@@ -73,6 +73,7 @@
     bf16x8 At[4][2], B0[2][2], B1[2][2];
     const char* cA = (const char*)g.A + (size_t)cur.pm * tstepA; const char* cB = (const char*)g.Bt + (size_t)cur.pn * tstepB;
     S.a_ready(cur);
+    if constexpr (Epi::HAS_PF) E.prefetch(cur, tid);
     if constexpr (SP2) {
         PG8_STAGE(PG8_SB(0, 0), cB, voffB); PG8_STAGE(PG8_SB(0, 1), cB + hstepB, voffB); PG8_STAGE(PG8_SA(0, 0), cA, voffA); PG8_STAGE(PG8_SA(0, 1), cA + hstepA, voffA);
         if (wr == 1) PG8_BAR;
@@ -135,6 +136,7 @@
 #pragma unroll
                     for (int n = 0; n < 2; ++n) acc[a][b][m][n] = (f32x4){0.f, 0.f, 0.f, 0.f};
         cur = nxt; cA = nA; cB = nB; ++ui;
+        if constexpr (Epi::HAS_PF) E.prefetch(cur, tid);
         if constexpr (ALIGN_EPI) { if (wr == 1) PG8_BAR; }
     }
     PG8_WAIT_V(0);
@@ -171,7 +173,7 @@
 constexpr size_t MiB = 1u << 20;
 constexpr size_t WS_WA = 1 * MiB, WS_WB = 14 * MiB, WS_WUP = 18 * MiB, WS_WDN = 26 * MiB, WS_XB = 34 * MiB, WS_DT = 166 * MiB, WS_BIG = 175 * MiB;
 constexpr size_t WS_O = WS_BIG + 396 * MiB, WS_CK = WS_BIG + 528 * MiB, WS_CV = WS_BIG + 560 * MiB, WS_END = WS_BIG + 792 * MiB;
-constexpr size_t WS_AUX = WS_END, WS_ST0 = WS_AUX, WS_ST1 = WS_AUX + 2304 * 1024, WS_CSA = WS_AUX + 4608 * 1024, WS_BWA = WS_CSA + 32 * 1024, WS_CSU = WS_CSA + 64 * 1024, WS_BWU = WS_CSA + 80 * 1024, WS_END2 = WS_AUX + 5 * MiB;
+constexpr size_t WS_AUX = WS_END, WS_ST0 = WS_AUX, WS_ST1 = WS_AUX + 2304 * 1024, WS_CSA = WS_AUX + 4608 * 1024, WS_BWA = WS_CSA + 32 * 1024, WS_CSU = WS_CSA + 64 * 1024, WS_BWU = WS_CSA + 80 * 1024, WS_MR0 = WS_AUX + 4736 * 1024, WS_MR1 = WS_AUX + 5312 * 1024, WS_WDN1 = WS_AUX + 6 * MiB, WS_END2 = WS_AUX + 14 * MiB;
 constexpr float FXS = 1048576.f, FXI = 1.f / 1048576.f;
 typedef long long i64x2_t __attribute__((ext_vector_type(2)));
 constexpr int LDS_BYTES = 147456;
@@ -197,29 +199,37 @@
 
 namespace pg8 {
 struct RowNorm {
-    const float* st; const float* cs; const float* bw;
+    const float* st; const float* cs; const float* bw; float* mr_out;
+    PG8_LAS float* T;
     float mu[2][4], rs[2][4]; f32x4 c[2][2], b[2][2];
-    __device__ __forceinline__ void load(const Unit& u, int wr, int wc, int fr, int fq) {
+    __device__ __forceinline__ void load(const Unit& u, int wr, int wc, int fr, int fq, const f32x4 pfa, const f32x4 pfb) {
         if (!st) return;
+        const int tid = (wr * 4 + wc) * 64 + fq * 16 + fr;
+        if (tid < 256) { const float mean = ((pfa[0] + pfa[2]) + (pfb[0] + pfb[2])) * (1.f / 1024.f), var = ((pfa[1] + pfa[3]) + (pfb[1] + pfb[3])) * (1.f / 1024.f) - mean * mean;
+            const f32x2_t mrv = {mean, 1.0f / sqrtf(var + LN_EPS)};
+            *(PG8_LAS f32x2_t*)(T + 2 * tid) = mrv;
+            if (mr_out && u.pn == 0) *(f32x2_t*)(mr_out + 2 * (unsigned)(u.pm * BM + tid)) = mrv; }
+        const int cb = u.pn * BM + wc * 32 + 8 * fq;
+#pragma unroll
+        for (int bj = 0; bj < 2; ++bj)
+#pragma unroll
+            for (int n = 0; n < 2; ++n) { c[bj][n] = *(const f32x4*)(cs + cb + bj * HALF + 4 * n); b[bj][n] = *(const f32x4*)(bw + cb + bj * HALF + 4 * n); }
+        asm volatile("s_waitcnt lgkmcnt(0)" ::: "memory"); __builtin_amdgcn_s_barrier(); asm volatile("" ::: "memory");
 #pragma unroll
         for (int ai = 0; ai < 2; ++ai)
 #pragma unroll
-            for (int m = 0; m < 4; ++m) { const float* sp = st + 8 * (unsigned)(u.pm * BM + ai * HALF + wr * 64 + m * 16 + fr); const f32x4 pa = *(const f32x4*)sp, pb = *(const f32x4*)(sp + 4);
-                const float mean = ((pa[0] + pa[2]) + (pb[0] + pb[2])) * (1.f / 1024.f), var = ((pa[1] + pa[3]) + (pb[1] + pb[3])) * (1.f / 1024.f) - mean * mean; mu[ai][m] = mean; rs[ai][m] = 1.0f / sqrtf(var + LN_EPS); }
-        const int cb = u.pn * BM + wc * 32 + 8 * fq;
-#pragma unroll
-        for (int bj = 0; bj < 2; ++bj)
-#pragma unroll
-            for (int n = 0; n < 2; ++n) { c[bj][n] = *(const f32x4*)(cs + cb + bj * HALF + 4 * n); b[bj][n] = *(const f32x4*)(bw + cb + bj * HALF + 4 * n); }
+            for (int m = 0; m < 4; ++m) { const f32x2_t v = *(const PG8_LAS f32x2_t*)(T + 2 * (ai * HALF + wr * 64 + m * 16 + fr)); mu[ai][m] = v.x; rs[ai][m] = v.y; }
     }
     __device__ __forceinline__ f32x4 apply(const f32x4 a, int ai, int m, int bj, int n) const { return st ? (a - c[bj][n] * mu[ai][m]) * rs[ai][m] + b[bj][n] : a; }
 };
+#define PG8_PF_MEMBERS mutable f32x4 pfa, pfb; static constexpr bool HAS_PF = true; \
+    __device__ __forceinline__ void prefetch(const Unit& u, int tid) const { if (st && tid < 256) { const float* sp = st + 8 * (unsigned)(u.pm * BM + tid); pfa = *(const f32x4*)sp; pfb = *(const f32x4*)(sp + 4); } }
 struct EpiQKV {
     static constexpr bool PERM = true, AFTER_DRAIN = false;
-    bf16_t* QKV; float* out; int li; const float* st; const float* cs; const float* bw;
+    bf16_t* QKV; float* out; int li; const float* st; const float* cs; const float* bw; float* mr_out; PG8_LAS float* T; PG8_PF_MEMBERS
     __device__ __forceinline__ void operator()(const f32x4 (&acc)[2][2][4][2], const Unit& u, int wr, int wc, int fr, int fq) const {
         asm volatile("" : "+v"(fr));
-        RowNorm rn; rn.st = st; rn.cs = cs; rn.bw = bw; rn.load(u, wr, wc, fr, fq);
+        RowNorm rn; rn.st = st; rn.cs = cs; rn.bw = bw; rn.mr_out = mr_out; rn.T = T; rn.load(u, wr, wc, fr, fq, pfa, pfb);
         float* fdst = nullptr;
         if (u.pn >= 4) {
             const bool isv = u.pn >= 8;
@@ -241,10 +251,10 @@
 };
 struct EpiBf16Plain {
     static constexpr bool PERM = true, AFTER_DRAIN = false;
-    bf16_t* O; int ldc; int relu2; const float* st; const float* cs; const float* bw;
+    bf16_t* O; int ldc; int relu2; const float* st; const float* cs; const float* bw; float* mr_out; PG8_LAS float* T; PG8_PF_MEMBERS
     __device__ __forceinline__ void operator()(const f32x4 (&acc)[2][2][4][2], const Unit& u, int wr, int wc, int fr, int fq) const {
         asm volatile("" : "+v"(fr));
-        RowNorm rn; rn.st = st; rn.cs = cs; rn.bw = bw; rn.load(u, wr, wc, fr, fq);
+        RowNorm rn; rn.st = st; rn.cs = cs; rn.bw = bw; rn.mr_out = mr_out; rn.T = T; rn.load(u, wr, wc, fr, fq, pfa, pfb);
         const int col0 = u.pn * BM + wc * 32 + 8 * fq;
 #pragma unroll
         for (int ai = 0; ai < 2; ++ai)
@@ -259,10 +269,10 @@
 };
 struct EpiSsmIn {
     static constexpr bool PERM = true, AFTER_DRAIN = false;
-    bf16_t* P; float* DT; const float* st; const float* cs; const float* bw;
+    bf16_t* P; float* DT; const float* st; const float* cs; const float* bw; float* mr_out; PG8_LAS float* T; PG8_PF_MEMBERS
     __device__ __forceinline__ void operator()(const f32x4 (&acc)[2][2][4][2], const Unit& u, int wr, int wc, int fr, int fq) const {
         asm volatile("" : "+v"(fr));
-        RowNorm rn; rn.st = st; rn.cs = cs; rn.bw = bw; rn.load(u, wr, wc, fr, fq);
+        RowNorm rn; rn.st = st; rn.cs = cs; rn.bw = bw; rn.mr_out = mr_out; rn.T = T; rn.load(u, wr, wc, fr, fq, pfa, pfb);
         if (u.pn < 24) {
             const int col0 = u.pn * BM + wc * 32 + 8 * fq;
 #pragma unroll
@@ -284,46 +294,44 @@
     }
 };
 struct EpiResid {
-    static constexpr bool PERM = true, AFTER_DRAIN = false;
+    static constexpr bool PERM = true, AFTER_DRAIN = false, HAS_PF = false;
     bf16_t* XB; const float* st_in; const float* gin; const float* bin; float* st_out; PG8_LAS float* P;
     static constexpr int DEPTH = 1;
     __device__ __forceinline__ void operator()(const f32x4 (&acc)[2][2][4][2], const Unit& u, int wr, int wc, int fr, int fq) const {
         asm volatile("" : "+v"(fr));
         const int col0 = u.pn * BM + wc * 32 + 8 * fq;
         const unsigned rowb0 = (unsigned)(u.pm * BM + wr * 64 + fr);
-        u32x4 xv[DEPTH + 1][2]; f32x4 pa[DEPTH + 1], pb[DEPTH + 1];
-#define RES_LOAD(q_) do { const unsigned row_ = rowb0 + (unsigned)((((q_) >> 2) * HALF) + ((q_) & 3) * 16); const bf16_t* rp_ = XB + row_ * D + col0; \
-            xv[(q_) % (DEPTH + 1)][0] = *(const u32x4*)rp_; xv[(q_) % (DEPTH + 1)][1] = *(const u32x4*)(rp_ + HALF); \
-            if (st_in) { pa[(q_) % (DEPTH + 1)] = *(const f32x4*)(st_in + 8 * row_); pb[(q_) % (DEPTH + 1)] = *(const f32x4*)(st_in + 8 * row_ + 4); } } while (0)
-#pragma unroll
-        for (int q = 0; q < DEPTH; ++q) RES_LOAD(q);
-#pragma unroll
-        for (int q = 0; q < 8; ++q) {
-            const int ai = q >> 2, m = q & 3, sl = q % (DEPTH + 1);
-            if (q + DEPTH < 8) RES_LOAD(q + DEPTH);
-            f32x4 gq[2][2], bq[2][2];
-            if (st_in) { int c_ = col0; asm volatile("" : "+v"(c_));
-#pragma unroll
-                for (int bj = 0; bj < 2; ++bj) { gq[bj][0] = *(const f32x4*)(gin + c_ + bj * HALF); gq[bj][1] = *(const f32x4*)(gin + c_ + bj * HALF + 4); bq[bj][0] = *(const f32x4*)(bin + c_ + bj * HALF); bq[bj][1] = *(const f32x4*)(bin + c_ + bj * HALF + 4); } }
+#pragma unroll
+        for (int ai = 0; ai < 2; ++ai) {
+            u32x4 xv[4][2]; f32x2_t mr[4];
+#pragma unroll
+            for (int m = 0; m < 4; ++m) { const unsigned row_ = rowb0 + (unsigned)(ai * HALF + m * 16); const bf16_t* rp_ = XB + row_ * D + col0;
+                xv[m][0] = *(const u32x4*)rp_; xv[m][1] = *(const u32x4*)(rp_ + HALF);
+                if (st_in) mr[m] = *(const f32x2_t*)(st_in + 2 * row_); else mr[m] = (f32x2_t){0.f, 1.f}; }
             asm volatile("" ::: "memory");
-            const unsigned row = rowb0 + (unsigned)(ai * HALF + m * 16);
-            bf16_t* rowb = XB + row * D + col0;
-            float mean = 0.f, rstd = 1.f;
-            if (st_in) { mean = ((pa[sl][0] + pa[sl][2]) + (pb[sl][0] + pb[sl][2])) * (1.f / 1024.f); rstd = 1.0f / sqrtf(((pa[sl][1] + pa[sl][3]) + (pb[sl][1] + pb[sl][3])) * (1.f / 1024.f) - mean * mean + LN_EPS); }
-            float s1 = 0.f, s2 = 0.f;
-#pragma unroll
-            for (int bj = 0; bj < 2; ++bj) {
-                const u32x4 xw = xv[sl][bj];
-                f32x4 x0 = (f32x4){bflo(xw.x), bfhi(xw.x), bflo(xw.y), bfhi(xw.y)}, x1 = (f32x4){bflo(xw.z), bfhi(xw.z), bflo(xw.w), bfhi(xw.w)};
-                if (st_in) { x0 = (x0 - mean) * rstd * gq[bj][0] + bq[bj][0]; x1 = (x1 - mean) * rstd * gq[bj][1] + bq[bj][1]; }
-                const f32x4 v0 = x0 * ALPHA + acc[ai][bj][m][0], v1 = x1 * ALPHA + acc[ai][bj][m][1];
-                u32x4 w; w.x = pk2(v0[0], v0[1]); w.y = pk2(v0[2], v0[3]); w.z = pk2(v1[0], v1[1]); w.w = pk2(v1[2], v1[3]); *(u32x4*)(rowb + bj * HALF) = w;
-                s1 += ((v0[0] + v0[1]) + (v0[2] + v0[3])) + ((v1[0] + v1[1]) + (v1[2] + v1[3]));
-                s2 += ((v0[0] * v0[0] + v0[1] * v0[1]) + (v0[2] * v0[2] + v0[3] * v0[3])) + ((v1[0] * v1[0] + v1[1] * v1[1]) + (v1[2] * v1[2] + v1[3] * v1[3])); }
-            s1 += __shfl_xor(s1, 16); s2 += __shfl_xor(s2, 16); s1 += __shfl_xor(s1, 32); s2 += __shfl_xor(s2, 32);
-            if (fq == 0) *(PG8_LAS f32x2_t*)(P + ((ai * HALF + wr * 64 + m * 16 + fr) * 4 + wc) * 2) = (f32x2_t){s1, s2};
+#pragma unroll
+            for (int m = 0; m < 4; ++m) {
+                const unsigned row = rowb0 + (unsigned)(ai * HALF + m * 16);
+                bf16_t* rowb = XB + row * D + col0;
+                float mean = 0.f, rstd = 1.f;
+                if (st_in) { mean = mr[m].x; rstd = mr[m].y; }
+                float s1 = 0.f, s2 = 0.f;
+#pragma unroll
+                for (int bj = 0; bj < 2; ++bj) {
+                    const u32x4 xw = xv[m][bj];
+                    f32x4 x0 = (f32x4){bflo(xw.x), bfhi(xw.x), bflo(xw.y), bfhi(xw.y)}, x1 = (f32x4){bflo(xw.z), bfhi(xw.z), bflo(xw.w), bfhi(xw.w)};
+                    if (st_in) { int c_ = col0 + bj * HALF; asm volatile("" : "+v"(c_));
+                        const f32x4 g0 = *(const f32x4*)(gin + c_), g1 = *(const f32x4*)(gin + c_ + 4), b0 = *(const f32x4*)(bin + c_), b1 = *(const f32x4*)(bin + c_ + 4);
+                        x0 = (x0 - mean) * rstd * g0 + b0; x1 = (x1 - mean) * rstd * g1 + b1; }
+                    const f32x4 v0 = x0 * ALPHA + acc[ai][bj][m][0], v1 = x1 * ALPHA + acc[ai][bj][m][1];
+                    u32x4 w; w.x = pk2(v0[0], v0[1]); w.y = pk2(v0[2], v0[3]); w.z = pk2(v1[0], v1[1]); w.w = pk2(v1[2], v1[3]); *(u32x4*)(rowb + bj * HALF) = w;
+                    s1 += ((v0[0] + v0[1]) + (v0[2] + v0[3])) + ((v1[0] + v1[1]) + (v1[2] + v1[3]));
+                    s2 += ((v0[0] * v0[0] + v0[1] * v0[1]) + (v0[2] * v0[2] + v0[3] * v0[3])) + ((v1[0] * v1[0] + v1[1] * v1[1]) + (v1[2] * v1[2] + v1[3] * v1[3])); }
+                s1 += __shfl_xor(s1, 16); s2 += __shfl_xor(s2, 16); s1 += __shfl_xor(s1, 32); s2 += __shfl_xor(s2, 32);
+                if (fq == 0) *(PG8_LAS f32x2_t*)(P + ((ai * HALF + wr * 64 + m * 16 + fr) * 4 + wc) * 2) = (f32x2_t){s1, s2};
+            }
+            asm volatile("" ::: "memory");
         }
-#undef RES_LOAD
         asm volatile("s_waitcnt lgkmcnt(0)" ::: "memory"); __builtin_amdgcn_s_barrier(); asm volatile("" ::: "memory");
         const int tid = (wr * 4 + wc) * 64 + fq * 16 + fr;
         if (tid < 256) { const f32x4 qa = *(const PG8_LAS f32x4*)(P + tid * 8), qb = *(const PG8_LAS f32x4*)(P + tid * 8 + 4);
@@ -514,18 +522,17 @@
         const float* tb = tbl + h * 513;
         const float cbias = tb[512];
         const int jb0 = smp ? 0 : (c >= 8 ? 0 : 8 - c);
+#define ATT_SRC(jb_, Kp_, Vp_, pitch_) do { \
+            if (!smp) { Kp_ = QKV + ((size_t)b * 2048 + 64 * (c - 8 + (jb_))) * 3072 + 1024 + h * 64; Vp_ = Kp_ + 1024; pitch_ = 3072; } \
+            else if ((jb_) < 8) { Kp_ = CK + ((size_t)b * 512 + 64 * (jb_)) * 1024 + h * 64; Vp_ = CV + ((size_t)b * 512 + 64 * (jb_)) * 1024 + h * 64; pitch_ = 1024; } \
+            else { Kp_ = QKV + ((size_t)MP + b * 64) * 3072 + 1024 + h * 64; Vp_ = Kp_ + 1024; pitch_ = 3072; } } while (0)
+#define ATT_LOAD(kf_, vr_, jb_) do { const bf16 *Kp_, *Vp_; int pitch_; ATT_SRC(jb_, Kp_, Vp_, pitch_); \
+            _Pragma("unroll") for (int rb = 0; rb < 2; ++rb) _Pragma("unroll") for (int ks = 0; ks < 4; ++ks) kf_[rb][ks] = *(const bf16x8*)(Kp_ + (size_t)(32 * rb + l31) * pitch_ + 16 * ks + 8 * hh); \
+            _Pragma("unroll") for (int i = 0; i < 8; ++i) vr_[i] = *(const bf16x8*)(Vp_ + (size_t)(8 * i + (lane >> 3)) * pitch_ + 8 * (lane & 7)); } while (0)
+        bf16x8 kf[2][4], vr[8], kn[2][4], vn[8];
+        ATT_LOAD(kf, vr, jb0);
         for (int jb = jb0; jb <= 8; ++jb) {
-            const bf16 *Kp, *Vp; int pitch;
-            if (!smp) { Kp = QKV + ((size_t)b * 2048 + 64 * (c - 8 + jb)) * 3072 + 1024 + h * 64; Vp = Kp + 1024; pitch = 3072; }
-            else if (jb < 8) { Kp = CK + ((size_t)b * 512 + 64 * jb) * 1024 + h * 64; Vp = CV + ((size_t)b * 512 + 64 * jb) * 1024 + h * 64; pitch = 1024; }
-            else { Kp = QKV + ((size_t)MP + b * 64) * 3072 + 1024 + h * 64; Vp = Kp + 1024; pitch = 3072; }
-            bf16x8 kf[2][4], vr[8];
-#pragma unroll
-            for (int rb = 0; rb < 2; ++rb)
-#pragma unroll
-                for (int ks = 0; ks < 4; ++ks) kf[rb][ks] = *(const bf16x8*)(Kp + (size_t)(32 * rb + l31) * pitch + 16 * ks + 8 * hh);
-#pragma unroll
-            for (int i = 0; i < 8; ++i) vr[i] = *(const bf16x8*)(Vp + (size_t)(8 * i + (lane >> 3)) * pitch + 8 * (lane & 7));
+            if (jb < 8) ATT_LOAD(kn, vn, jb + 1);
             asm volatile("" ::: "memory");
 #pragma unroll
             for (int i = 0; i < 8; ++i) *(bf16x8*)(vt + ((8 * i + (lane >> 3)) * 72 + 8 * (lane & 7)) * 2) = vr[i];
@@ -574,7 +581,15 @@
                     }
                 }
             asm volatile("" ::: "memory");
+#pragma unroll
+            for (int rb = 0; rb < 2; ++rb)
+#pragma unroll
+                for (int ks = 0; ks < 4; ++ks) kf[rb][ks] = kn[rb][ks];
+#pragma unroll
+            for (int i = 0; i < 8; ++i) vr[i] = vn[i];
         }
+#undef ATT_LOAD
+#undef ATT_SRC
         const float inv = 1.0f / (lsum + __shfl_xor(lsum, 32));
         bf16* orow = O + (qrow0 + l31) * D + h * 64 + 4 * hh;
 #pragma unroll
@@ -837,9 +852,9 @@
         else if (sub == 1) {
 #if !defined(ONLY_SUB) || ONLY_SUB == 1
             pg8::StaticOrder S;
-            if (!ssm) { pg8::Gemm g{XB, WA, M, 3072, D, D}; S.init(M, 3072, F.G, F.bid); pg8::EpiQKV E{BIG, X, li, L > 0 ? ST0 : (const float*)nullptr, (const float*)(ws + WS_CSA), (const float*)(ws + WS_BWA)};
+            if (!ssm) { pg8::Gemm g{XB, WA, M, 3072, D, D}; S.init(M, 3072, F.G, F.bid); pg8::EpiQKV E{BIG, X, li, L > 0 ? ST0 : (const float*)nullptr, (const float*)(ws + WS_CSA), (const float*)(ws + WS_BWA), (float*)(ws + WS_MR0), (PG8_LAS float*)(glds + 131072 + 8192)};
                 pg8::gemm_phase<pg8::EpiQKV, pg8::StaticOrder, true, true>(glds, g, S, E); }
-            else { pg8::Gemm g{XB, WA, M, NPROJ_PAD, D, D}; S.init(M, NPROJ_PAD, F.G, F.bid); pg8::EpiSsmIn E{BIG, DT, ST0, (const float*)(ws + WS_CSA), (const float*)(ws + WS_BWA)};
+            else { pg8::Gemm g{XB, WA, M, NPROJ_PAD, D, D}; S.init(M, NPROJ_PAD, F.G, F.bid); pg8::EpiSsmIn E{BIG, DT, ST0, (const float*)(ws + WS_CSA), (const float*)(ws + WS_BWA), (float*)(ws + WS_MR0), (PG8_LAS float*)(glds + 131072 + 8192)};
                 pg8::gemm_phase<pg8::EpiSsmIn, pg8::StaticOrder, true, true>(glds, g, S, E); }
 #endif
         } else if (sub == 2) {
@@ -856,14 +871,14 @@
 #endif
         } else if (sub == 3) {
 #if !defined(ONLY_SUB) || ONLY_SUB == 3
-            pg8::StaticOrder S; S.init(M, D, F.G, F.bid); pg8::EpiResid E{XB, L > 0 ? ST0 : (const float*)nullptr, AIN(21) + (L > 0 ? L - 1 : 0) * D, AIN(22) + (L > 0 ? L - 1 : 0) * D, ST1, (PG8_LAS float*)(glds + 131072)};
+            pg8::StaticOrder S; S.init(M, D, F.G, F.bid); pg8::EpiResid E{XB, L > 0 ? (const float*)(ws + WS_MR0) : (const float*)nullptr, AIN(21) + (L > 0 ? L - 1 : 0) * D, AIN(22) + (L > 0 ? L - 1 : 0) * D, ST1, (PG8_LAS float*)(glds + 131072)};
             if (!ssm) { pg8::Gemm g{OB, WB, M, D, D, D}; pg8::gemm_phase<pg8::EpiResid, pg8::StaticOrder, true, true>(glds, g, S, E); }
             else { pg8::Gemm g{BIG, WB, M, D, 2048, LDP}; pg8::gemm_phase<pg8::EpiResid, pg8::StaticOrder, true, true>(glds, g, S, E); }
 #endif
         } else if (sub == 4) ln_phase(F, X, XB, AIN(17) + L * D, AIN(18) + L * D);
         else if (sub == 5) {
 #if !defined(ONLY_SUB) || ONLY_SUB == 5
- pg8::Gemm g{XB, WUP, M, DFF, D, D}; pg8::StaticOrder S; S.init(M, DFF, F.G, F.bid); pg8::EpiBf16Plain E{BIG, DFF, 1, ST1, (const float*)(ws + WS_CSU), (const float*)(ws + WS_BWU)};
+ pg8::Gemm g{XB, WUP, M, DFF, D, D}; pg8::StaticOrder S; S.init(M, DFF, F.G, F.bid); pg8::EpiBf16Plain E{BIG, DFF, 1, ST1, (const float*)(ws + WS_CSU), (const float*)(ws + WS_BWU), (float*)(ws + WS_MR1), (PG8_LAS float*)(glds + 131072 + 8192)};
             pg8::gemm_phase<pg8::EpiBf16Plain, pg8::StaticOrder, true, true>(glds, g, S, E);
 #endif
  }
@@ -871,11 +886,11 @@
 #if !defined(ONLY_SUB) || ONLY_SUB == 6
  pg8::Gemm g{BIG, WDN, M, D, DFF, DFF}; pg8::StaticOrder S; S.init(M, D, F.G, F.bid);
 #ifdef PROBE_DN
-            { pg8::EpiBf16Plain E0{(bf16*)(ws + WS_CK), D, 0, (const float*)nullptr, (const float*)nullptr, (const float*)nullptr};
+            { pg8::EpiBf16Plain E0{(bf16*)(ws + WS_CK), D, 0, (const float*)nullptr, (const float*)nullptr, (const float*)nullptr, (float*)nullptr, (PG8_LAS float*)(glds + 131072 + 8192)};
               pg8::gemm_phase<pg8::EpiBf16Plain, pg8::StaticOrder, true, true>(glds, g, S, E0);
               XcdBarrier xb_; xb_.bar = (unsigned*)AIN(24); xb_.x = xb_xcc_id(); xb_.st = (volatile LAS unsigned*)(glds + (LDS_BYTES - 16)); xcd_barrier(xb_); }
 #endif
- pg8::EpiResid E{XB, ST1, AIN(17) + L * D, AIN(18) + L * D, ST0, (PG8_LAS float*)(glds + 131072)};
+ pg8::EpiResid E{XB, (const float*)(ws + WS_MR1), AIN(17) + L * D, AIN(18) + L * D, ST0, (PG8_LAS float*)(glds + 131072)};
             pg8::gemm_phase<pg8::EpiResid, pg8::StaticOrder, true, true>(glds, g, S, E);
 #endif
  }
```

After: 11.00 ms. 1.02x faster.
